# Kernel tuning notes

Measured on AMD Instinct MI355X. Metric: run time of the kernel, lower is better.

The kernel has to match this reference:

```python
"""Two-layer chunk-causal hybrid encoder trunk.

Layer 0 (even): one combined input projection feeds two parallel head groups,
  A = forgetting attention (FoX, data-dependent cumulative-sum logit bias, per-frame causal)
  B = chunked attention over own chunk + 8 previous chunks with a learned clipped relative-position bias;
  head outputs are concatenated into one output projection.
Layer 1 (odd): one combined input projection feeds
  C = stick-breaking attention (strictly causal, log-space stick-breaking weights)
  D = multi-head latent attention (low-rank q / kv compression, decoupled rotary key);
  concatenated into one output projection.
Every layer: pre-RMSNorm residual mixer, then pre-RMSNorm residual squared-ReLU MLP. Final RMSNorm.

Inputs: x (BATCH, SEQ, D_MODEL) float32, positions (BATCH, SEQ) int32 (stream frame index).
Output: (BATCH, SEQ, D_MODEL).
"""
import jax, jax.numpy as jnp
from jax import lax
import numpy as np

D_MODEL = 1024
BATCH = 4
SEQ = 4096
DEPTH = 2

CHUNK = 64
QBLOCK = 128
HEAD_DIM = 64
EPS = 1e-6
H_FOX = 8
H_CHK = 8
N_LEFT_CHUNKS = 8
BAND = (N_LEFT_CHUNKS + 1) * CHUNK
REL_CLIP = 256
N_REL = CHUNK - 1 + REL_CLIP + 1
FORGET_BIAS = 3.0
H_SB = 8
H_MLA = 8
Q_LORA = 384
KV_LORA = 256
NOPE_DIM = 64
ROPE_DIM = 32
V_DIM = 64
ROPE_THETA = 10000.0
D_FF = 4 * D_MODEL
N_EVEN = (DEPTH + 1) // 2
N_ODD = DEPTH // 2

W_FOX = H_FOX * HEAD_DIM
W_CHK = H_CHK * HEAD_DIM
W_SB = H_SB * HEAD_DIM
W_MLA = H_MLA * V_DIM
SPLIT_AB = [W_FOX, W_FOX, W_FOX, H_FOX, W_CHK, W_CHK, W_CHK]
SPLIT_CD = [W_SB, W_SB, W_SB, Q_LORA, KV_LORA, ROPE_DIM]
IN_AB = sum(SPLIT_AB)
IN_CD = sum(SPLIT_CD)
MIX_AB = W_FOX + W_CHK
MIX_CD = W_SB + W_MLA


def _split(h, sizes):
    return jnp.split(h, np.cumsum(sizes)[:-1].tolist(), axis=-1)


def rmsnorm(x, g):
    xf = x.astype(jnp.float32)
    y = xf * lax.rsqrt(jnp.mean(xf * xf, axis=-1, keepdims=True) + EPS)
    return (y * g.astype(jnp.float32)).astype(x.dtype)


def rope(x, positions):
    half = ROPE_DIM // 2
    inv_freq = ROPE_THETA ** (-jnp.arange(half, dtype=jnp.float32) / half)
    ang = positions.astype(jnp.float32)[..., None] * inv_freq
    cos = jnp.cos(ang)[:, :, None, :]
    sin = jnp.sin(ang)[:, :, None, :]
    x1 = x[..., :half].astype(jnp.float32)
    x2 = x[..., half:].astype(jnp.float32)
    out = jnp.concatenate([x1 * cos - x2 * sin, x2 * cos + x1 * sin], axis=-1)
    return out.astype(x.dtype)


def _sweep_query_blocks(block_fn, seq):
    out = lax.map(block_fn, jnp.arange(seq // QBLOCK))
    nb, b, qb, h, dv = out.shape
    return jnp.moveaxis(out, 0, 1).reshape(b, nb * qb, h, dv)


def fox_attention(q, k, v, log_f):
    seq = q.shape[1]
    scale = HEAD_DIM ** -0.5
    cum = jnp.transpose(jnp.cumsum(log_f, axis=1), (0, 2, 1))
    k_pos = jnp.arange(seq)

    def block(i):
        start = i * QBLOCK
        qb = lax.dynamic_slice_in_dim(q, start, QBLOCK, axis=1)
        cq = lax.dynamic_slice_in_dim(cum, start, QBLOCK, axis=2)
        q_pos = start + jnp.arange(QBLOCK)
        s = jnp.einsum('bqhd,bkhd->bhqk', qb, k).astype(jnp.float32) * scale
        s = s + cq[..., :, None] - cum[..., None, :]
        mask = k_pos[None, :] <= q_pos[:, None]
        p = jax.nn.softmax(jnp.where(mask, s, -jnp.inf), axis=-1)
        return jnp.einsum('bhqk,bkhd->bqhd', p.astype(v.dtype), v)

    return _sweep_query_blocks(block, seq)


def chunked_relpos_attention(q, k, v, rel_bias):
    b, seq, h, d = q.shape
    nc = seq // CHUNK
    left = N_LEFT_CHUNKS * CHUNK
    scale = HEAD_DIM ** -0.5

    def band(t):
        tp = jnp.pad(t, ((0, 0), (left, 0), (0, 0), (0, 0)))
        tp = tp.reshape(b, nc + N_LEFT_CHUNKS, CHUNK, h, d)
        return jnp.concatenate([tp[:, i:i + nc] for i in range(N_LEFT_CHUNKS + 1)], axis=2)

    kb, vb = band(k), band(v)
    qc = q.reshape(b, nc, CHUNK, h, d)
    rel = np.arange(CHUNK)[:, None] + left - np.arange(BAND)[None, :]
    rel_idx = np.clip(rel, -(CHUNK - 1), REL_CLIP) + (CHUNK - 1)
    bias = rel_bias[:, rel_idx].astype(jnp.float32)
    s = jnp.einsum('bcqhd,bckhd->bhcqk', qc, kb).astype(jnp.float32) * scale
    s = s + bias[None, :, None]
    key_abs = jnp.arange(nc)[:, None] * CHUNK - left + jnp.arange(BAND)[None, :]
    valid = (key_abs >= 0)[None, None, :, None, :]
    p = jax.nn.softmax(jnp.where(valid, s, -jnp.inf), axis=-1)
    out = jnp.einsum('bhcqk,bckhd->bcqhd', p.astype(v.dtype), vb)
    return out.reshape(b, seq, h, d)


def stick_breaking_attention(q, k, v):
    seq = q.shape[1]
    scale = HEAD_DIM ** -0.5
    k_pos = jnp.arange(seq)

    def block(i):
        start = i * QBLOCK
        qb = lax.dynamic_slice_in_dim(q, start, QBLOCK, axis=1)
        q_pos = start + jnp.arange(QBLOCK)
        z = jnp.einsum('bqhd,bkhd->bhqk', qb, k).astype(jnp.float32) * scale
        mask = k_pos[None, :] < q_pos[:, None]
        log_beta = jax.nn.log_sigmoid(z)
        log_keep = jnp.where(mask, jax.nn.log_sigmoid(-z), 0.0)
        suffix = lax.cumsum(log_keep, axis=3, reverse=True) - log_keep
        a = jnp.where(mask, jnp.exp(log_beta + suffix), 0.0)
        return jnp.einsum('bhqk,bkhd->bqhd', a.astype(v.dtype), v)

    return _sweep_query_blocks(block, seq)


def mla_attention(q_nope, q_rope, k_nope, k_rope, v):
    seq = q_nope.shape[1]
    scale = (NOPE_DIM + ROPE_DIM) ** -0.5
    k_chunk = jnp.arange(seq) // CHUNK

    def block(i):
        start = i * QBLOCK
        qn = lax.dynamic_slice_in_dim(q_nope, start, QBLOCK, axis=1)
        qr = lax.dynamic_slice_in_dim(q_rope, start, QBLOCK, axis=1)
        q_chunk = (start + jnp.arange(QBLOCK)) // CHUNK
        s = (jnp.einsum('bqhd,bkhd->bhqk', qn, k_nope)
             + jnp.einsum('bqhr,bkr->bhqk', qr, k_rope)).astype(jnp.float32) * scale
        mask = k_chunk[None, :] <= q_chunk[:, None]
        p = jax.nn.softmax(jnp.where(mask, s, -jnp.inf), axis=-1)
        return jnp.einsum('bhqk,bkhd->bqhd', p.astype(v.dtype), v)

    return _sweep_query_blocks(block, seq)


def even_mixer(h, w_in, b_forget, rel_bias, w_out):
    b, s, _ = h.shape
    qa, ka, va, fa, qb, kb, vb = _split(h @ w_in, SPLIT_AB)
    heads = lambda t, n: t.reshape(b, s, n, HEAD_DIM)
    log_f = jax.nn.log_sigmoid((fa + b_forget).astype(jnp.float32))
    o_a = fox_attention(heads(qa, H_FOX), heads(ka, H_FOX), heads(va, H_FOX), log_f)
    o_b = chunked_relpos_attention(heads(qb, H_CHK), heads(kb, H_CHK), heads(vb, H_CHK), rel_bias)
    o = jnp.concatenate([o_a.reshape(b, s, W_FOX), o_b.reshape(b, s, W_CHK)], axis=-1)
    return o @ w_out


def odd_mixer(h, positions, w_in, q_norm, kv_norm, w_uq, w_ukv, w_out):
    b, s, _ = h.shape
    qc, kc, vc, c_q, c_kv, k_r = _split(h @ w_in, SPLIT_CD)
    heads = lambda t, n, d: t.reshape(b, s, n, d)
    o_c = stick_breaking_attention(heads(qc, H_SB, HEAD_DIM), heads(kc, H_SB, HEAD_DIM), heads(vc, H_SB, HEAD_DIM))
    q_full = heads(rmsnorm(c_q, q_norm) @ w_uq, H_MLA, NOPE_DIM + ROPE_DIM)
    q_nope, q_rope = q_full[..., :NOPE_DIM], rope(q_full[..., NOPE_DIM:], positions)
    kv_full = heads(rmsnorm(c_kv, kv_norm) @ w_ukv, H_MLA, NOPE_DIM + V_DIM)
    k_nope, v_d = kv_full[..., :NOPE_DIM], kv_full[..., NOPE_DIM:]
    k_rope = rope(k_r[:, :, None, :], positions)[:, :, 0, :]
    o_d = mla_attention(q_nope, q_rope, k_nope, k_rope, v_d)
    o = jnp.concatenate([o_c.reshape(b, s, W_SB), o_d.reshape(b, s, W_MLA)], axis=-1)
    return o @ w_out


def squared_relu_mlp(h, w_up, w_down):
    return jnp.square(jax.nn.relu(h @ w_up)) @ w_down


def setup_inputs(seed: int = 0) -> dict:
    key = jax.random.key(seed)
    ks = jax.random.split(key, 20)
    nrm = lambda k, shape, fan_in: jax.random.normal(k, shape, jnp.float32) * fan_in ** -0.5
    gain = lambda k, shape: 1.0 + 0.05 * jax.random.normal(k, shape, jnp.float32)
    x = jax.random.normal(ks[0], (BATCH, SEQ, D_MODEL), jnp.float32)
    offset = jax.random.randint(ks[1], (BATCH, 1), 0, 100000, dtype=jnp.int32)
    positions = offset + jnp.arange(SEQ, dtype=jnp.int32)[None, :]
    return {
        "x": x,
        "positions": positions,
        "norm_mix": gain(ks[2], (DEPTH, D_MODEL)),
        "norm_mlp": gain(ks[3], (DEPTH, D_MODEL)),
        "norm_final": gain(ks[4], (D_MODEL,)),
        "w_in_ab": nrm(ks[5], (N_EVEN, D_MODEL, IN_AB), D_MODEL),
        "b_forget": FORGET_BIAS + 0.5 * jax.random.normal(ks[6], (N_EVEN, H_FOX), jnp.float32),
        "rel_bias": 0.2 * jax.random.normal(ks[7], (N_EVEN, H_CHK, N_REL), jnp.float32),
        "w_out_ab": nrm(ks[8], (N_EVEN, MIX_AB, D_MODEL), MIX_AB),
        "w_in_cd": nrm(ks[9], (N_ODD, D_MODEL, IN_CD), D_MODEL),
        "q_norm": gain(ks[10], (N_ODD, Q_LORA)),
        "kv_norm": gain(ks[11], (N_ODD, KV_LORA)),
        "w_uq": nrm(ks[12], (N_ODD, Q_LORA, H_MLA * (NOPE_DIM + ROPE_DIM)), Q_LORA),
        "w_ukv": nrm(ks[13], (N_ODD, KV_LORA, H_MLA * (NOPE_DIM + V_DIM)), KV_LORA),
        "w_out_cd": nrm(ks[14], (N_ODD, MIX_CD, D_MODEL), MIX_CD),
        "w_up": nrm(ks[15], (DEPTH, D_MODEL, D_FF), D_MODEL),
        "w_down": nrm(ks[16], (DEPTH, D_FF, D_MODEL), D_FF),
    }


def reference(x, positions, norm_mix, norm_mlp, norm_final, w_in_ab, b_forget, rel_bias, w_out_ab,
              w_in_cd, q_norm, kv_norm, w_uq, w_ukv, w_out_cd, w_up, w_down):
    for layer in range(DEPTH):
        h = rmsnorm(x, norm_mix[layer])
        if layer % 2 == 0:
            e = layer // 2
            x = x + even_mixer(h, w_in_ab[e], b_forget[e], rel_bias[e], w_out_ab[e])
        else:
            o = layer // 2
            x = x + odd_mixer(h, positions, w_in_cd[o], q_norm[o], kv_norm[o], w_uq[o], w_ukv[o], w_out_cd[o])
        x = x + squared_relu_mlp(rmsnorm(x, norm_mlp[layer]), w_up[layer], w_down[layer])
    return rmsnorm(x, norm_final)
```

## Files before the change

### kernel.hip

```cpp
#include <hip/hip_runtime.h>
#include <hip/hip_cooperative_groups.h>
#include <cstdio>
#include <cstdint>
#include <cmath>
namespace cg = cooperative_groups;
namespace pg8 {
#define PG8_LAS __attribute__((address_space(3)))
typedef unsigned short bf16_t;
typedef short bf16x8 __attribute__((ext_vector_type(8)));
typedef float f32x4 __attribute__((ext_vector_type(4)));
typedef unsigned u32x4 __attribute__((ext_vector_type(4)));
constexpr int BM = 256, BK = 64, HALF = 128, HTB = HALF * BK * 2  , STAGE_BYTES = 8 * HTB, NXCD = 8, WGM = 8;

__host__ __device__ __forceinline__ int lds_byte(int r, int c) { const int st = (r >> 4) * 2 + (c >> 5), rr = r & 15, cc = c & 31, ob = rr * 64 + cc * 2; return st * 1024 + (ob ^ (((ob >> 9) & 1) << 5)); }
__host__ __device__ __forceinline__ void stage_rc(int b, int& R, int& C) { const int st = b / 1024, sb = b % 1024, swz = sb ^ (((sb >> 9) & 1) << 5); R = (st >> 1) * 16 + swz / 64; C = (st & 1) * 32 + (swz % 64) / 2; }
__host__ __device__ __forceinline__ int perm32(int rho) { const int n = rho >> 4, i = rho & 15; return 8 * (i >> 2) + 4 * n + (i & 3); }

struct Unit { int pm, pn; };
struct Gemm { const bf16_t* A; const bf16_t* Bt; int M, N, K; };

struct StaticOrder {
    int nM, nN, nwg, G, c;
    __host__ __device__ void init(int M, int N, int G_, int c_) { nM = M / BM; nN = N / BM; nwg = nM * nN; G = G_; c = c_; }
    __host__ __device__ bool next(int i, Unit& u) const {
        const long L = (long)i * G + c; if (L >= nwg) return false;
        int wgid = (int)L; { const int q = nwg / NXCD, r = nwg % NXCD, xcd = wgid % NXCD, off = wgid / NXCD; wgid = (xcd < r ? xcd * (q + 1) : r * (q + 1) + (xcd - r) * q) + off; }
        const int nig = WGM * nN, gid = wgid / nig, fm = gid * WGM, gsz = (nM - fm) < WGM ? (nM - fm) : WGM;
        u.pm = fm + ((wgid % nig) % gsz); u.pn = (wgid % nig) / gsz; return true;
    }
    __device__ __forceinline__ void a_ready(const Unit&) const {}
    __device__ __forceinline__ void done(const Unit&) const {}
};

__device__ __forceinline__ unsigned cvt_pk_bf16(float lo, float hi) { unsigned r; asm volatile("v_cvt_pk_bf16_f32 %0, %1, %2" : "=v"(r) : "v"(lo), "v"(hi)); return r; }
template <class Epi, class Sched, bool ALIGN_EPI = false, bool SP2 = false>
__device__ __forceinline__ void gemm_phase(PG8_LAS unsigned char* lds, const Gemm g, const Sched& S, const Epi& E) {
    const int tid = threadIdx.x, wid = __builtin_amdgcn_readfirstlane(tid >> 6), lane = tid & 63, wr = wid >> 2, wc = wid & 3, fr = lane & 15, fq = lane >> 4;
    const int K = g.K, nt = K / BK;
    unsigned voffA[2], voffB[2];
#pragma unroll
    for (int i = 0; i < 2; ++i) { int R, C; stage_rc(tid * 16 + i * 8192, R, C); const int Rb = Epi::PERM ? ((R & ~31) + perm32(R & 31)) : R;
        voffA[i] = (unsigned)(R * K + C) * 2u; voffB[i] = (unsigned)(Rb * K + C) * 2u; }
    const size_t kstep = (size_t)(BK * 2);
    const size_t hstep = (size_t)HALF * K * 2;
    const size_t tstep = 2 * hstep;
    const unsigned ldsw = (unsigned)wid * 1024u;
    const int aoff = lds_byte(wr * 64 + fr, fq * 8), boff = lds_byte(wc * 32 + fr, fq * 8);
#define PG8_SA(b, h) (((b) * 2 + (h)) * HTB)
#define PG8_SB(b, h) ((4 + (b) * 2 + (h)) * HTB)
#define PG8_STAGE(bufoff, gbase, voff) do { _Pragma("unroll") for (int _i = 0; _i < 2; ++_i) \
        __builtin_amdgcn_global_load_lds((const unsigned*)((const char*)(gbase) + (voff)[_i]), (PG8_LAS unsigned*)(lds + (bufoff) + ldsw + _i * 8192), 16, 0, 0); } while (0)
#define PG8_LDA(dst, b, h) do { _Pragma("unroll") for (int m = 0; m < 4; ++m) _Pragma("unroll") for (int k = 0; k < 2; ++k) dst[m][k] = *(const PG8_LAS bf16x8*)(lds + PG8_SA(b, h) + aoff + m * 2048 + k * 1024); } while (0)
#define PG8_LDB(dst, b, h) do { _Pragma("unroll") for (int n = 0; n < 2; ++n) _Pragma("unroll") for (int k = 0; k < 2; ++k) dst[n][k] = *(const PG8_LAS bf16x8*)(lds + PG8_SB(b, h) + boff + n * 2048 + k * 1024); } while (0)
#define PG8_MMA(ai, bj, At, Bt) do { __builtin_amdgcn_s_setprio(1); _Pragma("unroll") for (int m = 0; m < 4; ++m) _Pragma("unroll") for (int n = 0; n < 2; ++n) _Pragma("unroll") for (int k = 0; k < 2; ++k) \
        acc[ai][bj][m][n] = __builtin_amdgcn_mfma_f32_16x16x32_bf16(Bt[n][k], At[m][k], acc[ai][bj][m][n], 0, 0, 0); __builtin_amdgcn_s_setprio(0); } while (0)
#define PG8_WAIT_V(n) asm volatile("s_waitcnt vmcnt(" #n ")" ::: "memory")
#define PG8_WAIT_L(n) asm volatile("s_waitcnt lgkmcnt(" #n ")" ::: "memory")
#define PG8_BAR __builtin_amdgcn_s_barrier()
#define PG8_SCHED __builtin_amdgcn_sched_barrier(0)
    Unit cur, nxt; int ui = 0;
    if (!S.next(0, cur)) return;
    f32x4 acc[2][2][4][2];
#pragma unroll
    for (int a = 0; a < 2; ++a)
#pragma unroll
        for (int b = 0; b < 2; ++b)
#pragma unroll
            for (int m = 0; m < 4; ++m)
#pragma unroll
                for (int n = 0; n < 2; ++n) acc[a][b][m][n] = (f32x4){0.f, 0.f, 0.f, 0.f};
    bf16x8 At[4][2], B0[2][2], B1[2][2];
    const char* cA = (const char*)g.A + (size_t)cur.pm * tstep; const char* cB = (const char*)g.Bt + (size_t)cur.pn * tstep;
    S.a_ready(cur);
    if constexpr (SP2) {
        PG8_STAGE(PG8_SB(0, 0), cB, voffB); PG8_STAGE(PG8_SB(0, 1), cB + hstep, voffB); PG8_STAGE(PG8_SA(0, 0), cA, voffA); PG8_STAGE(PG8_SA(0, 1), cA + hstep, voffA);
        if (wr == 1) PG8_BAR;
        PG8_WAIT_V(2); PG8_BAR;
        PG8_STAGE(PG8_SB(1, 0), cB + kstep, voffB); PG8_STAGE(PG8_SA(1, 0), cA + kstep, voffA); PG8_STAGE(PG8_SB(1, 1), cB + hstep + kstep, voffB);
        PG8_WAIT_V(6); PG8_BAR;
    } else {
        PG8_STAGE(PG8_SB(0, 0), cB, voffB); PG8_STAGE(PG8_SA(0, 0), cA, voffA); PG8_STAGE(PG8_SB(0, 1), cB + hstep, voffB); PG8_STAGE(PG8_SA(0, 1), cA + hstep, voffA);
        if (wr == 1) PG8_BAR;
        PG8_WAIT_V(4); PG8_BAR;
        PG8_STAGE(PG8_SB(1, 0), cB + kstep, voffB); PG8_STAGE(PG8_SA(1, 0), cA + kstep, voffA); PG8_STAGE(PG8_SB(1, 1), cB + hstep + kstep, voffB);
        PG8_WAIT_V(6); PG8_BAR;
    }
    for (;;) {
        const bool has_next = S.next(ui + 1, nxt);
        const char* nA = has_next ? (const char*)g.A + (size_t)nxt.pm * tstep : cA; const char* nB = has_next ? (const char*)g.Bt + (size_t)nxt.pn * tstep : cB;
        for (int t = 0; t < nt; t += 2) {
            const bool last = (t == nt - 2);
            const char* a1 = cA + (size_t)(t + 1) * kstep;
            const char* a2 = last ? nA : cA + (size_t)(t + 2) * kstep; const char* b2 = last ? nB : cB + (size_t)(t + 2) * kstep;
            const char* a3 = a2 + kstep; const char* b3 = b2 + kstep;
            if (last && has_next) S.a_ready(nxt);
            if constexpr (SP2) {
            PG8_LDB(B0, 0, 0); PG8_LDB(B1, 0, 1); PG8_SCHED; PG8_LDA(At, 0, 0); PG8_STAGE(PG8_SA(1, 1), a1 + hstep, voffA);
            PG8_WAIT_V(8); PG8_WAIT_L(0); PG8_BAR; PG8_MMA(0, 0, At, B0); PG8_MMA(0, 1, At, B1); PG8_BAR; PG8_SCHED;
            PG8_LDA(At, 0, 1); PG8_STAGE(PG8_SB(0, 0), b2, voffB); PG8_STAGE(PG8_SB(0, 1), b2 + hstep, voffB); PG8_STAGE(PG8_SA(0, 0), a2, voffA);
            PG8_WAIT_V(8); PG8_WAIT_L(0); PG8_BAR; PG8_MMA(1, 0, At, B0); PG8_MMA(1, 1, At, B1); PG8_BAR; PG8_SCHED;
            PG8_LDB(B0, 1, 0); PG8_LDB(B1, 1, 1); PG8_SCHED; PG8_LDA(At, 1, 0); PG8_STAGE(PG8_SA(0, 1), a2 + hstep, voffA);
            PG8_WAIT_V(8); PG8_WAIT_L(0); PG8_BAR; PG8_MMA(0, 0, At, B0); PG8_MMA(0, 1, At, B1); PG8_BAR; PG8_SCHED;
            PG8_LDA(At, 1, 1); PG8_STAGE(PG8_SB(1, 0), b3, voffB); PG8_STAGE(PG8_SB(1, 1), b3 + hstep, voffB); PG8_STAGE(PG8_SA(1, 0), a3, voffA);
            PG8_WAIT_V(8); PG8_WAIT_L(0); PG8_BAR; PG8_MMA(1, 0, At, B0); PG8_MMA(1, 1, At, B1); PG8_BAR; PG8_SCHED;
            } else {
            PG8_LDB(B0, 0, 0); PG8_SCHED; PG8_LDA(At, 0, 0); PG8_STAGE(PG8_SA(1, 1), a1 + hstep, voffA);
            PG8_WAIT_L(8); PG8_BAR; PG8_WAIT_L(0); PG8_MMA(0, 0, At, B0); PG8_BAR; PG8_SCHED;
            PG8_LDB(B1, 0, 1); PG8_STAGE(PG8_SB(0, 0), b2, voffB);
            PG8_BAR; PG8_WAIT_L(0); PG8_MMA(0, 1, At, B1); PG8_BAR;
            PG8_LDA(At, 0, 1); PG8_STAGE(PG8_SA(0, 0), a2, voffA);
            PG8_BAR; PG8_WAIT_L(0); PG8_MMA(1, 0, At, B0); PG8_BAR; PG8_SCHED;
            PG8_STAGE(PG8_SB(0, 1), b2 + hstep, voffB);
            PG8_WAIT_V(6); PG8_BAR; PG8_MMA(1, 1, At, B1); PG8_BAR;
            PG8_LDB(B0, 1, 0); PG8_SCHED; PG8_LDA(At, 1, 0); PG8_STAGE(PG8_SA(0, 1), a2 + hstep, voffA);
            PG8_WAIT_L(8); PG8_BAR; PG8_WAIT_L(0); PG8_MMA(0, 0, At, B0); PG8_BAR; PG8_SCHED;
            PG8_LDB(B1, 1, 1); PG8_STAGE(PG8_SB(1, 0), b3, voffB);
            PG8_BAR; PG8_WAIT_L(0); PG8_MMA(0, 1, At, B1); PG8_BAR;
            PG8_LDA(At, 1, 1); PG8_STAGE(PG8_SA(1, 0), a3, voffA);
            PG8_BAR; PG8_WAIT_L(0); PG8_MMA(1, 0, At, B0); PG8_BAR; PG8_SCHED;
            PG8_STAGE(PG8_SB(1, 1), b3 + hstep, voffB);
            PG8_WAIT_V(6); PG8_BAR; PG8_MMA(1, 1, At, B1); PG8_BAR;
            }
        }
        if constexpr (ALIGN_EPI) { if (wr == 0) PG8_BAR; }
        if constexpr (!Epi::AFTER_DRAIN) { E(acc, cur, wr, wc, fr, fq); S.done(cur); }
        if (!has_next) break;
#pragma unroll
        for (int a = 0; a < 2; ++a)
#pragma unroll
            for (int b = 0; b < 2; ++b)
#pragma unroll
                for (int m = 0; m < 4; ++m)
#pragma unroll
                    for (int n = 0; n < 2; ++n) acc[a][b][m][n] = (f32x4){0.f, 0.f, 0.f, 0.f};
        cur = nxt; cA = nA; cB = nB; ++ui;
        if constexpr (ALIGN_EPI) { if (wr == 1) PG8_BAR; }
    }
    PG8_WAIT_V(0);
    if constexpr (!ALIGN_EPI) { if (wr == 0) PG8_BAR; }
    PG8_BAR;
    if constexpr (Epi::AFTER_DRAIN) { E.fused(acc, cur, wr, wc, fr, fq, lds, wid, lane); S.done(cur); }
#undef PG8_SA
#undef PG8_SB
#undef PG8_STAGE
#undef PG8_LDA
#undef PG8_LDB
#undef PG8_MMA
#undef PG8_WAIT_V
#undef PG8_WAIT_L
#undef PG8_BAR
#undef PG8_SCHED
}
}

namespace pg8 {
template <int RELU2> struct EpiStore {
    static constexpr bool PERM = true, AFTER_DRAIN = false;
    bf16_t* O; int ldc;
    __device__ __forceinline__ void operator()(const f32x4 (&acc)[2][2][4][2], const Unit& u, int wr, int wc, int fr, int fq) const {
        const int row0 = u.pm * BM + wr * 64 + fr, col0 = u.pn * BM + wc * 32 + 8 * fq;
#pragma unroll
        for (int ai = 0; ai < 2; ++ai)
#pragma unroll
            for (int m = 0; m < 4; ++m) { bf16_t* rowp = O + (size_t)(row0 + ai * HALF + m * 16) * ldc + col0;
#pragma unroll
                for (int bj = 0; bj < 2; ++bj) { f32x4 v0 = acc[ai][bj][m][0], v1 = acc[ai][bj][m][1];
                    if (RELU2) {
#pragma unroll
                        for (int e = 0; e < 4; ++e) { const float a = fmaxf(v0[e], 0.f), b = fmaxf(v1[e], 0.f); v0[e] = a * a; v1[e] = b * b; } }
                    u32x4 w; w.x = cvt_pk_bf16(v0[0], v0[1]); w.y = cvt_pk_bf16(v0[2], v0[3]); w.z = cvt_pk_bf16(v1[0], v1[1]); w.w = cvt_pk_bf16(v1[2], v1[3]);
                    *(u32x4*)(rowp + bj * HALF) = w; } }
    }
};
struct EpiResid {
    static constexpr bool PERM = false, AFTER_DRAIN = false;
    const float* base; float* out; int ldc;
    __device__ __forceinline__ void operator()(const f32x4 (&acc)[2][2][4][2], const Unit& u, int wr, int wc, int fr, int fq) const {
        const int row0 = u.pm * BM + wr * 64 + fr, col0 = u.pn * BM + wc * 32 + 4 * fq;
#pragma unroll
        for (int ai = 0; ai < 2; ++ai)
#pragma unroll
            for (int m = 0; m < 4; ++m) { const size_t off = (size_t)(row0 + ai * HALF + m * 16) * ldc + col0;
#pragma unroll
                for (int bj = 0; bj < 2; ++bj)
#pragma unroll
                    for (int n = 0; n < 2; ++n) { const size_t o = off + bj * HALF + n * 16; const f32x4 bs = *(const f32x4*)(base + o); *(f32x4*)(out + o) = bs + acc[ai][bj][m][n]; } }
    }
};
struct EpiQRope {
    static constexpr bool PERM = false, AFTER_DRAIN = false;
    bf16_t* O; int ldc; const float* tab;
    __device__ __forceinline__ void operator()(const f32x4 (&acc)[2][2][4][2], const Unit& u, int wr, int wc, int fr, int fq) const {
        typedef unsigned u32x2 __attribute__((ext_vector_type(2)));
        const int row0 = u.pm * BM + wr * 64 + fr;
#pragma unroll
        for (int ai = 0; ai < 2; ++ai)
#pragma unroll
            for (int m = 0; m < 4; ++m) { const int row = row0 + ai * HALF + m * 16;
                const f32x4 cs = *(const f32x4*)(tab + (size_t)row * 32 + 4 * fq), sn = *(const f32x4*)(tab + (size_t)row * 32 + 16 + 4 * fq);
#pragma unroll
                for (int bj = 0; bj < 2; ++bj) { const int cgp = u.pn * BM + bj * HALF + wc * 32;
                    f32x4 x1 = acc[ai][bj][m][0], x2 = acc[ai][bj][m][1];
                    if ((cgp % 96) == 64) { const f32x4 o1 = x1 * cs - x2 * sn, o2 = x2 * cs + x1 * sn; x1 = o1; x2 = o2; }
                    bf16_t* op = O + (size_t)row * ldc + cgp + 4 * fq;
                    u32x2 w1, w2; w1.x = cvt_pk_bf16(x1[0], x1[1]); w1.y = cvt_pk_bf16(x1[2], x1[3]); w2.x = cvt_pk_bf16(x2[0], x2[1]); w2.y = cvt_pk_bf16(x2[2], x2[3]);
                    *(u32x2*)op = w1; *(u32x2*)(op + 16) = w2; }
                asm volatile("" ::: "memory"); }
    }
};
}

#define DI __device__ __forceinline__
#define LAS __attribute__((address_space(3)))
typedef unsigned short bf16_t;
typedef short bf16x8 __attribute__((ext_vector_type(8)));
typedef short s16x4 __attribute__((ext_vector_type(4)));
typedef float f32x4 __attribute__((ext_vector_type(4)));
typedef float f32x16 __attribute__((ext_vector_type(16)));
typedef unsigned u32x4 __attribute__((ext_vector_type(4)));
typedef unsigned u32x2 __attribute__((ext_vector_type(2)));

constexpr int BATCH = 4, SEQ = 4096, DM = 1024, MT = BATCH * SEQ, DFF = 4096;
constexpr int LD_AB = 3072, LD_CD = 2304, NSRC_AB = 3080, NSRC_CD = 2208;
constexpr int NWAVES = 8, NTHREADS = 512;
constexpr float LOG2E = 1.4426950408889634f, LN2 = 0.6931471805599453f, EPS = 1e-6f;
constexpr size_t MiB = 1u << 20;
constexpr size_t WS_WINAB = 0, WS_WOUTAB = 6 * MiB, WS_WINCD = 8 * MiB, WS_WUQ = 13 * MiB, WS_WUKV = 14 * MiB, WS_WOUTCD = 15 * MiB;
constexpr size_t WS_WUP0 = 17 * MiB, WS_WUP1 = 25 * MiB, WS_WDN0 = 33 * MiB, WS_WDN1 = 41 * MiB;
constexpr size_t WS_LOGF = 49 * MiB, WS_CUM = 49 * MiB + 512 * 1024, WS_TAB = 50 * MiB, WS_KR = 52 * MiB;
constexpr size_t WS_XN = 54 * MiB, WS_CQN = 54 * MiB, WS_CKVN = 66 * MiB, WS_O = 86 * MiB;
constexpr size_t WS_BIG = 118 * MiB, WS_QF = 190 * MiB, WS_KVF = 214 * MiB, WS_CTL = 246 * MiB, CTL_BYTES = 65536, WS_END = 247 * MiB;
constexpr int LDS_BYTES = 147456, MISC_OFF = 131072 + 320;

DI float bf2f(unsigned short v) { return __uint_as_float((unsigned)v << 16); }
DI unsigned pk2(float lo, float hi) { typedef float f2 __attribute__((ext_vector_type(2))); typedef __bf16 b2 __attribute__((ext_vector_type(2))); f2 v = {lo, hi}; b2 b = __builtin_convertvector(v, b2); return __builtin_bit_cast(unsigned, b); }
DI float wave_sum(float v) {
#pragma unroll
    for (int o = 1; o < 64; o <<= 1) v += __shfl_xor(v, o);
    return v;
}
DI float fexp2(float x) { return __builtin_amdgcn_exp2f(x); }
DI float flog2(float x) { return __builtin_amdgcn_logf(x); }

DI void transpose_item(const float* W, int K, int ldn, int src_col0, bf16_t* WT, int dst_row0, int nblk, LAS float* scr, int item, int lane) {
    const int kb = item / nblk, nb = item % nblk, k0 = 64 * kb, n0 = 32 * nb;
#pragma unroll 8
    for (int i = 0; i < 32; ++i) { const int kk = 2 * i + (lane >> 5); scr[kk * 33 + (lane & 31)] = W[(size_t)(k0 + kk) * ldn + src_col0 + n0 + (lane & 31)]; }
    asm volatile("s_waitcnt lgkmcnt(0)" ::: "memory");
    const int c = lane & 7;
#pragma unroll
    for (int j = 0; j < 4; ++j) { const int n = (lane >> 3) + 8 * j; const LAS float* s = scr + (8 * c) * 33 + n;
        u32x4 o; o.x = pk2(s[0 * 33], s[1 * 33]); o.y = pk2(s[2 * 33], s[3 * 33]); o.z = pk2(s[4 * 33], s[5 * 33]); o.w = pk2(s[6 * 33], s[7 * 33]);
        *(u32x4*)(WT + (size_t)(dst_row0 + n0 + n) * K + k0 + 8 * c) = o; }
    asm volatile("s_waitcnt lgkmcnt(0)" ::: "memory");
}

template <bool FA> DI void norm_rows_bf16(const float* src, const float* gain, bf16_t* dst, int gw, int ngw, int lane, const LAS float* wfaT, const float* b_forget, float* logf_out) {
    f32x4 g[4];
#pragma unroll
    for (int j = 0; j < 4; ++j) g[j] = ((const f32x4*)gain)[64 * j + lane];
    for (int row = gw; row < MT; row += ngw) {
        const f32x4* xr = (const f32x4*)(src + (size_t)row * DM) + lane;
        f32x4 v[4]; float s = 0.f;
#pragma unroll
        for (int j = 0; j < 4; ++j) { v[j] = xr[64 * j]; s += (v[j].x * v[j].x + v[j].y * v[j].y) + (v[j].z * v[j].z + v[j].w * v[j].w); }
        const float rstd = 1.0f / sqrtf(wave_sum(s) * (1.f / DM) + EPS);
#pragma unroll
        for (int j = 0; j < 4; ++j) v[j] = v[j] * rstd * g[j];
        unsigned long long* o8 = (unsigned long long*)(dst + (size_t)row * DM) + lane;
#pragma unroll
        for (int j = 0; j < 4; ++j) o8[64 * j] = (unsigned long long)pk2(v[j].x, v[j].y) | ((unsigned long long)pk2(v[j].z, v[j].w) << 32);
        if (FA) {
            float mine = 0.f;
#pragma unroll
            for (int jj = 0; jj < 8; ++jj) { float a = 0.f;
#pragma unroll
                for (int j = 0; j < 4; ++j) { const f32x4 w = *(const LAS f32x4*)(wfaT + jj * 1024 + 256 * j + 4 * lane); a += (v[j].x * w.x + v[j].y * w.y) + (v[j].z * w.z + v[j].w * w.w); }
                a = wave_sum(a); if (lane == jj) mine = a; }
            if (lane < 8) { const float t = mine + b_forget[lane]; const float ls = fminf(t, 0.f) - log1pf(expf(-fabsf(t))); logf_out[(size_t)row * 8 + lane] = ls; }
        }
    }
}
DI void norm_rows_f32(float* buf, const float* gain, int gw, int ngw, int lane) {
    f32x4 g[4];
#pragma unroll
    for (int j = 0; j < 4; ++j) g[j] = ((const f32x4*)gain)[64 * j + lane];
    for (int row = gw; row < MT; row += ngw) {
        f32x4* xr = (f32x4*)(buf + (size_t)row * DM) + lane;
        f32x4 v[4]; float s = 0.f;
#pragma unroll
        for (int j = 0; j < 4; ++j) { v[j] = xr[64 * j]; s += (v[j].x * v[j].x + v[j].y * v[j].y) + (v[j].z * v[j].z + v[j].w * v[j].w); }
        const float rstd = 1.0f / sqrtf(wave_sum(s) * (1.f / DM) + EPS);
#pragma unroll
        for (int j = 0; j < 4; ++j) xr[64 * j] = v[j] * rstd * g[j];
    }
}

DI void sincos_d(double a, float& sn, float& cs) {
    const double n = rint(a * 0.63661977236758134308);
    const double r = fma(-n, 1.5707963267948966192, a) - n * 6.123233995736766e-17;
    const double r2 = r * r;
    double sp = -2.5052108385441718775e-8; sp = sp * r2 + 2.7557319223985890653e-6; sp = sp * r2 - 1.9841269841269841270e-4; sp = sp * r2 + 8.3333333333333333333e-3; sp = sp * r2 - 1.6666666666666666667e-1; sp = r + r * r2 * sp;
    double cp = 2.0876756987868098979e-9; cp = cp * r2 - 2.7557319223985890653e-7; cp = cp * r2 + 2.4801587301587301587e-5; cp = cp * r2 - 1.3888888888888888889e-3; cp = cp * r2 + 4.1666666666666666667e-2; cp = cp * r2 - 0.5; cp = 1.0 + r2 * cp;
    const int q = (int)((long long)n & 3);
    const double s_ = (q == 0) ? sp : (q == 1) ? cp : (q == 2) ? -sp : -cp;
    const double c_ = (q == 0) ? cp : (q == 1) ? -sp : (q == 2) ? -cp : sp;
    sn = (float)s_; cs = (float)c_;
}
DI float inv_freq_f(int i) {
    float r = 1.0f;
    r = (i == 1) ? 0.56234132519034908f : r;
    r = (i == 2) ? 0.31622776601683794f : r;
    r = (i == 3) ? 0.17782794100389228f : r;
    r = (i == 4) ? 0.1f : r;
    r = (i == 5) ? 0.056234132519034911f : r;
    r = (i == 6) ? 0.031622776601683791f : r;
    r = (i == 7) ? 0.017782794100389229f : r;
    r = (i == 8) ? 0.01f : r;
    r = (i == 9) ? 0.0056234132519034910f : r;
    r = (i == 10) ? 0.0031622776601683794f : r;
    r = (i == 11) ? 0.0017782794100389228f : r;
    r = (i == 12) ? 0.001f : r;
    r = (i == 13) ? 0.00056234132519034907f : r;
    r = (i == 14) ? 0.00031622776601683794f : r;
    r = (i == 15) ? 0.00017782794100389227f : r;
    return r;
}
DI void mla_prep_rows(const bf16_t* PC, const int* pos, const float* q_norm, const float* kv_norm, bf16_t* cqn, bf16_t* ckvn, float* tab, bf16_t* KR, int gw, int ngw, int lane) {
    for (int row = gw; row < MT; row += ngw) {
        const bf16_t* pr = PC + (size_t)row * LD_CD;
        {
            float v[8]; float s = 0.f;
            if (lane < 48) { const u32x4 w = *(const u32x4*)(pr + 1536 + 8 * lane);
#pragma unroll
                for (int e = 0; e < 4; ++e) { v[2 * e] = __uint_as_float(w[e] << 16); v[2 * e + 1] = __uint_as_float(w[e] & 0xffff0000u); s += v[2 * e] * v[2 * e] + v[2 * e + 1] * v[2 * e + 1]; } }
            else {
#pragma unroll
                for (int e = 0; e < 8; ++e) v[e] = 0.f; }
            const float rstd = 1.0f / sqrtf(wave_sum(s) * (1.f / 384.f) + EPS);
            if (lane < 48) { const f32x4 g0 = *(const f32x4*)(q_norm + 8 * lane), g1 = *(const f32x4*)(q_norm + 8 * lane + 4);
                u32x4 o; o.x = pk2(v[0] * rstd * g0.x, v[1] * rstd * g0.y); o.y = pk2(v[2] * rstd * g0.z, v[3] * rstd * g0.w); o.z = pk2(v[4] * rstd * g1.x, v[5] * rstd * g1.y); o.w = pk2(v[6] * rstd * g1.z, v[7] * rstd * g1.w);
                *(u32x4*)(cqn + (size_t)row * 384 + 8 * lane) = o; }
        }
        {
            float v[8]; float s = 0.f;
            if (lane < 32) { const u32x4 w = *(const u32x4*)(pr + 1920 + 8 * lane);
#pragma unroll
                for (int e = 0; e < 4; ++e) { v[2 * e] = __uint_as_float(w[e] << 16); v[2 * e + 1] = __uint_as_float(w[e] & 0xffff0000u); s += v[2 * e] * v[2 * e] + v[2 * e + 1] * v[2 * e + 1]; } }
            else {
#pragma unroll
                for (int e = 0; e < 8; ++e) v[e] = 0.f; }
            const float rstd = 1.0f / sqrtf(wave_sum(s) * (1.f / 256.f) + EPS);
            if (lane < 32) { const f32x4 g0 = *(const f32x4*)(kv_norm + 8 * lane), g1 = *(const f32x4*)(kv_norm + 8 * lane + 4);
                u32x4 o; o.x = pk2(v[0] * rstd * g0.x, v[1] * rstd * g0.y); o.y = pk2(v[2] * rstd * g0.z, v[3] * rstd * g0.w); o.z = pk2(v[4] * rstd * g1.x, v[5] * rstd * g1.y); o.w = pk2(v[6] * rstd * g1.z, v[7] * rstd * g1.w);
                *(u32x4*)(ckvn + (size_t)row * 256 + 8 * lane) = o; }
        }
        if (lane < 16) {
            const float ang = (float)pos[row] * inv_freq_f(lane);
            float sn, cs; sincos_d((double)ang, sn, cs);
            tab[(size_t)row * 32 + lane] = cs; tab[(size_t)row * 32 + 16 + lane] = sn;
            const float x1 = bf2f(pr[2176 + lane]), x2 = bf2f(pr[2176 + 16 + lane]);
            KR[(size_t)row * 32 + lane] = (bf16_t)(pk2(x1 * cs - x2 * sn, 0.f) & 0xffffu);
            KR[(size_t)row * 32 + 16 + lane] = (bf16_t)(pk2(x2 * cs + x1 * sn, 0.f) & 0xffffu);
        }
    }
}

namespace att {
constexpr int KBUF = 13312, VBUF = 9216;
constexpr int OFF_K = 0, OFF_V = 2 * KBUF, OFF_C = OFF_V + 2 * VBUF, OFF_RB = OFF_C + 512, OFF_FLAG = OFF_RB + 1280, ATT_LDS = OFF_FLAG + 64;
DI f32x16 mfma(bf16x8 a, bf16x8 b, f32x16 c) { return __builtin_amdgcn_mfma_f32_32x32x16_bf16(a, b, c, 0, 0, 0); }
DI int crow(int i, int hh) { return (i & 3) + 8 * (i >> 2) + 4 * hh; }
DI bf16x8 packfrag(const f32x16& p, int s) { u32x4 w; w.x = pk2(p[8 * s], p[8 * s + 1]); w.y = pk2(p[8 * s + 2], p[8 * s + 3]); w.z = pk2(p[8 * s + 4], p[8 * s + 5]); w.w = pk2(p[8 * s + 6], p[8 * s + 7]); return __builtin_bit_cast(bf16x8, w); }
typedef short v4i16_t __attribute__((ext_vector_type(4)));
DI s16x4 vtr(const LAS unsigned char* p) { return __builtin_bit_cast(s16x4, __builtin_amdgcn_ds_read_tr16_b64_v4i16((LAS v4i16_t*)p)); }

struct Lane { int tid, lane, wid, r, hh, q4, p4, blk, srow, sch; };
DI Lane mklane() { Lane L; L.tid = threadIdx.x; L.lane = L.tid & 63; L.wid = __builtin_amdgcn_readfirstlane(L.tid >> 6); L.r = L.lane & 31; L.hh = L.lane >> 5;
    const int i16 = L.lane & 15; L.q4 = i16 >> 2; L.p4 = i16 & 3; L.blk = (L.lane >> 4) & 1; L.srow = L.tid >> 3; L.sch = L.tid & 7; return L; }

template <int NDS, int KSTRIDE> DI void qk_tile(f32x16& p0, f32x16& p1, const LAS unsigned char* Kb, const bf16x8* qf, const Lane& L) {
    const LAS unsigned char* ka = Kb + L.r * KSTRIDE + L.hh * 16;
#pragma unroll
    for (int i = 0; i < 16; ++i) { p0[i] = 0.f; p1[i] = 0.f; }
#pragma unroll
    for (int ds = 0; ds < NDS; ++ds) {
        const bf16x8 a0 = *(const LAS bf16x8*)(ka + ds * 32), a1 = *(const LAS bf16x8*)(ka + 32 * KSTRIDE + ds * 32);
        p0 = mfma(a0, qf[ds], p0); p1 = mfma(a1, qf[ds], p1); }
}
DI void pv_tile(f32x16& o0, f32x16& o1, const LAS unsigned char* Vb, const bf16x8 (&pf)[4], const Lane& L) {
    const LAS unsigned char* vb = Vb + (4 * L.hh + L.q4) * 144 + (16 * L.blk + 4 * L.p4) * 2;
#pragma unroll
    for (int f = 0; f < 4; ++f) { const LAS unsigned char* base = vb + (16 * f) * 144;
        { const s16x4 lo = vtr(base), hi = vtr(base + 8 * 144); const bf16x8 vf = __builtin_shufflevector(lo, hi, 0, 1, 2, 3, 4, 5, 6, 7); o0 = mfma(vf, pf[f], o0); }
        { const s16x4 lo = vtr(base + 64), hi = vtr(base + 8 * 144 + 64); const bf16x8 vf = __builtin_shufflevector(lo, hi, 0, 1, 2, 3, 4, 5, 6, 7); o1 = mfma(vf, pf[f], o1); } }
}
DI void online_softmax(f32x16& p0, f32x16& p1, float& m, float& l, f32x16& o0, f32x16& o1, bf16x8 (&pf)[4]) {
    float mt = fmaxf(p0[0], p1[0]);
#pragma unroll
    for (int i = 1; i < 16; ++i) mt = fmaxf(mt, fmaxf(p0[i], p1[i]));
    mt = fmaxf(mt, __shfl_xor(mt, 32));
    const float mn = fmaxf(m, mt), alpha = fexp2(m - mn); m = mn;
    float rs = 0.f;
#pragma unroll
    for (int i = 0; i < 16; ++i) { p0[i] = fexp2(p0[i] - mn); p1[i] = fexp2(p1[i] - mn); rs += p0[i] + p1[i]; }
    l = l * alpha + rs;
#pragma unroll
    for (int i = 0; i < 16; ++i) { o0[i] *= alpha; o1[i] *= alpha; }
    pf[0] = packfrag(p0, 0); pf[1] = packfrag(p0, 1); pf[2] = packfrag(p1, 0); pf[3] = packfrag(p1, 1);
}
DI void store_o(bf16_t* orow, const f32x16& o0, const f32x16& o1, float inv, int hh) {
#pragma unroll
    for (int g = 0; g < 4; ++g) {
        u32x2 w0, w1; w0.x = pk2(o0[4 * g] * inv, o0[4 * g + 1] * inv); w0.y = pk2(o0[4 * g + 2] * inv, o0[4 * g + 3] * inv);
        w1.x = pk2(o1[4 * g] * inv, o1[4 * g + 1] * inv); w1.y = pk2(o1[4 * g + 2] * inv, o1[4 * g + 3] * inv);
        *(u32x2*)(orow + 8 * g + 4 * hh) = w0; *(u32x2*)(orow + 32 + 8 * g + 4 * hh) = w1; }
}

DI void fox_unit(LAS unsigned char* lds, const bf16_t* PA, const float* cum, bf16_t* O, int b, int h, int qb) {
    const Lane L = mklane();
    const size_t rowbase = (size_t)b * SEQ;
    const int q0 = qb * 256, q0w = q0 + L.wid * 32, myq = q0w + L.r;
    const bf16_t* Qp = PA + (rowbase + myq) * LD_AB + h * 64;
    const bf16_t* Kp = PA + rowbase * LD_AB + 512 + h * 64;
    const bf16_t* Vp = Kp + 512;
    const float* cumh = cum + (size_t)(b * 8 + h) * SEQ;
    bf16x8 qf[4];
#pragma unroll
    for (int ds = 0; ds < 4; ++ds) qf[ds] = *(const bf16x8*)(Qp + 16 * ds + 8 * L.hh);
    const float cq2 = cumh[myq] * LOG2E, c1 = 0.125f * LOG2E;
    const int NT = (q0 + 256) / 64;
    float m = -INFINITY, l = 0.f; f32x16 o0, o1;
#pragma unroll
    for (int i = 0; i < 16; ++i) { o0[i] = 0.f; o1[i] = 0.f; }
    u32x4 kreg, vreg; float creg = 0.f;
#define FOX_LOAD(t) do { kreg = *(const u32x4*)(Kp + (size_t)((t) * 64 + L.srow) * LD_AB + L.sch * 8); vreg = *(const u32x4*)(Vp + (size_t)((t) * 64 + L.srow) * LD_AB + L.sch * 8); \
        if (L.tid < 64) creg = cumh[(t) * 64 + L.tid] * (-LOG2E); } while (0)
#define FOX_WRITE(bf) do { *(LAS u32x4*)(lds + OFF_K + (bf) * KBUF + L.srow * 144 + L.sch * 16) = kreg; *(LAS u32x4*)(lds + OFF_V + (bf) * VBUF + L.srow * 144 + L.sch * 16) = vreg; \
        if (L.tid < 64) *(LAS float*)(lds + OFF_C + (bf) * 256 + L.tid * 4) = creg; } while (0)
    FOX_LOAD(0); FOX_WRITE(0); __syncthreads();
    for (int t = 0; t < NT; ++t) {
        if (t + 1 < NT) FOX_LOAD(t + 1);
        const int k0 = t * 64, bf = t & 1;
        if (k0 <= q0w + 31) {
            f32x16 p0, p1;
            qk_tile<4, 144>(p0, p1, lds + OFF_K + bf * KBUF, qf, L);
            const LAS unsigned char* Cb = lds + OFF_C + bf * 256;
#pragma unroll
            for (int g = 0; g < 4; ++g) { const f32x4 ca = *(const LAS f32x4*)(Cb + (8 * g + 4 * L.hh) * 4), cb = *(const LAS f32x4*)(Cb + (32 + 8 * g + 4 * L.hh) * 4);
#pragma unroll
                for (int e = 0; e < 4; ++e) { p0[4 * g + e] = fmaf(p0[4 * g + e], c1, cq2 + ca[e]); p1[4 * g + e] = fmaf(p1[4 * g + e], c1, cq2 + cb[e]); } }
            if (k0 + 63 > q0w) {
#pragma unroll
                for (int i = 0; i < 16; ++i) { const int key = k0 + crow(i, L.hh); if (key > myq) p0[i] = -INFINITY; if (key + 32 > myq) p1[i] = -INFINITY; } }
            bf16x8 pf[4];
            online_softmax(p0, p1, m, l, o0, o1, pf);
            pv_tile(o0, o1, lds + OFF_V + bf * VBUF, pf, L);
        }
        if (t + 1 < NT) FOX_WRITE((t + 1) & 1);
        __syncthreads();
    }
#undef FOX_LOAD
#undef FOX_WRITE
    const float lt = l + __shfl_xor(l, 32);
    store_o(O + (rowbase + myq) * DM + h * 64, o0, o1, 1.0f / lt, L.hh);
}

DI void chk_unit(LAS unsigned char* lds, const bf16_t* PA, const float* rel_bias, bf16_t* O, int b, int h, int g4) {
    const Lane L = mklane();
    const size_t rowbase = (size_t)b * SEQ;
    const int cw = 4 * g4 + (L.wid >> 1), myq = 64 * cw + 32 * (L.wid & 1) + L.r;
    const bf16_t* Qp = PA + (rowbase + myq) * LD_AB + 1536 + h * 64;
    const bf16_t* Kp = PA + rowbase * LD_AB + 2048 + h * 64;
    const bf16_t* Vp = Kp + 512;
    bf16x8 qf[4];
#pragma unroll
    for (int ds = 0; ds < 4; ++ds) qf[ds] = *(const bf16x8*)(Qp + 16 * ds + 8 * L.hh);
    const float c1 = 0.125f * LOG2E;
    const int c_lo = (4 * g4 - 8) > 0 ? (4 * g4 - 8) : 0, NT = 4 * g4 + 4 - c_lo;
    LAS float* rb = (LAS float*)(lds + OFF_RB);
    if (L.tid < 320) rb[L.tid] = rel_bias[h * 320 + L.tid] * LOG2E;
    float m = -INFINITY, l = 0.f; f32x16 o0, o1;
#pragma unroll
    for (int i = 0; i < 16; ++i) { o0[i] = 0.f; o1[i] = 0.f; }
    u32x4 kreg, vreg;
#define CHK_LOAD(t) do { kreg = *(const u32x4*)(Kp + (size_t)((c_lo + (t)) * 64 + L.srow) * LD_AB + L.sch * 8); vreg = *(const u32x4*)(Vp + (size_t)((c_lo + (t)) * 64 + L.srow) * LD_AB + L.sch * 8); } while (0)
#define CHK_WRITE(bf) do { *(LAS u32x4*)(lds + OFF_K + (bf) * KBUF + L.srow * 144 + L.sch * 16) = kreg; *(LAS u32x4*)(lds + OFF_V + (bf) * VBUF + L.srow * 144 + L.sch * 16) = vreg; } while (0)
    CHK_LOAD(0); CHK_WRITE(0); __syncthreads();
    for (int t = 0; t < NT; ++t) {
        if (t + 1 < NT) CHK_LOAD(t + 1);
        const int kc = c_lo + t, bf = t & 1;
        if (kc >= cw - 8 && kc <= cw) {
            f32x16 p0, p1;
            qk_tile<4, 144>(p0, p1, lds + OFF_K + bf * KBUF, qf, L);
            if (cw - kc >= 5) { const float bb = rb[319];
#pragma unroll
                for (int i = 0; i < 16; ++i) { p0[i] = fmaf(p0[i], c1, bb); p1[i] = fmaf(p1[i], c1, bb); } }
            else {
#pragma unroll
                for (int i = 0; i < 16; ++i) { const int rel = myq - (64 * kc + crow(i, L.hh));
                    const int i0 = (rel < 256 ? rel : 256) + 63, i1 = (rel - 32 < 256 ? rel - 32 : 256) + 63;
                    p0[i] = fmaf(p0[i], c1, rb[i0]); p1[i] = fmaf(p1[i], c1, rb[i1]); } }
            bf16x8 pf[4];
            online_softmax(p0, p1, m, l, o0, o1, pf);
            pv_tile(o0, o1, lds + OFF_V + bf * VBUF, pf, L);
        }
        if (t + 1 < NT) CHK_WRITE((t + 1) & 1);
        __syncthreads();
    }
#undef CHK_LOAD
#undef CHK_WRITE
    const float lt = l + __shfl_xor(l, 32);
    store_o(O + (rowbase + myq) * DM + 512 + h * 64, o0, o1, 1.0f / lt, L.hh);
}

DI void mla_unit(LAS unsigned char* lds, const bf16_t* QF, const bf16_t* KVF, const bf16_t* KR, bf16_t* O, int b, int h, int qb) {
    const Lane L = mklane();
    const size_t rowbase = (size_t)b * SEQ;
    const int cw = 4 * qb + (L.wid >> 1), myq = 64 * cw + 32 * (L.wid & 1) + L.r;
    const bf16_t* Qp = QF + (rowbase + myq) * 768 + h * 96;
    const bf16_t* Kp = KVF + rowbase * 1024 + h * 128;
    const bf16_t* Vp = Kp + 64;
    const bf16_t* Rp = KR + rowbase * 32;
    bf16x8 qf[6];
#pragma unroll
    for (int ds = 0; ds < 6; ++ds) qf[ds] = *(const bf16x8*)(Qp + 16 * ds + 8 * L.hh);
    const float c1 = 0.10206207261596577f * LOG2E;
    const int NT = 4 * qb + 4;
    float m = -INFINITY, l = 0.f; f32x16 o0, o1;
#pragma unroll
    for (int i = 0; i < 16; ++i) { o0[i] = 0.f; o1[i] = 0.f; }
    u32x4 kreg, vreg, rreg;
#define MLA_LOAD(t) do { kreg = *(const u32x4*)(Kp + (size_t)((t) * 64 + L.srow) * 1024 + L.sch * 8); vreg = *(const u32x4*)(Vp + (size_t)((t) * 64 + L.srow) * 1024 + L.sch * 8); \
        if (L.tid < 256) rreg = *(const u32x4*)(Rp + (size_t)((t) * 64 + (L.tid >> 2)) * 32 + (L.tid & 3) * 8); } while (0)
#define MLA_WRITE(bf) do { *(LAS u32x4*)(lds + OFF_K + (bf) * KBUF + L.srow * 208 + L.sch * 16) = kreg; *(LAS u32x4*)(lds + OFF_V + (bf) * VBUF + L.srow * 144 + L.sch * 16) = vreg; \
        if (L.tid < 256) *(LAS u32x4*)(lds + OFF_K + (bf) * KBUF + (L.tid >> 2) * 208 + 128 + (L.tid & 3) * 16) = rreg; } while (0)
    MLA_LOAD(0); MLA_WRITE(0); __syncthreads();
    for (int t = 0; t < NT; ++t) {
        if (t + 1 < NT) MLA_LOAD(t + 1);
        const int bf = t & 1;
        if (t <= cw) {
            f32x16 p0, p1;
            qk_tile<6, 208>(p0, p1, lds + OFF_K + bf * KBUF, qf, L);
#pragma unroll
            for (int i = 0; i < 16; ++i) { p0[i] *= c1; p1[i] *= c1; }
            bf16x8 pf[4];
            online_softmax(p0, p1, m, l, o0, o1, pf);
            pv_tile(o0, o1, lds + OFF_V + bf * VBUF, pf, L);
        }
        if (t + 1 < NT) MLA_WRITE((t + 1) & 1);
        __syncthreads();
    }
#undef MLA_LOAD
#undef MLA_WRITE
    const float lt = l + __shfl_xor(l, 32);
    store_o(O + (rowbase + myq) * DM + 512 + h * 64, o0, o1, 1.0f / lt, L.hh);
}

DI void sb_sub(f32x16& p, float& R, int keybase, int myq, int hh, bool need_mask) {
    float lk[16], lb[16];
#pragma unroll
    for (int i = 0; i < 16; ++i) {
        const float z = p[i] * 0.125f, u = fexp2(-fabsf(z) * LOG2E), sp = fmaxf(z, 0.f) + flog2(1.0f + u) * LN2;
        const bool valid = !need_mask || (keybase + crow(i, hh)) < myq;
        lk[i] = valid ? -sp : 0.f; lb[i] = valid ? (z - sp) : -INFINITY; }
    float G[4], Gp[4];
#pragma unroll
    for (int g = 0; g < 4; ++g) { G[g] = (lk[4 * g] + lk[4 * g + 1]) + (lk[4 * g + 2] + lk[4 * g + 3]); Gp[g] = __shfl_xor(G[g], 32); }
    float acc = R;
#pragma unroll
    for (int g = 3; g >= 0; --g) {
        const float s3 = hh ? acc : acc + Gp[g];
        acc += G[g] + Gp[g];
        const float s2 = s3 + lk[4 * g + 3], s1 = s2 + lk[4 * g + 2], s0 = s1 + lk[4 * g + 1];
        p[4 * g + 3] = fexp2((lb[4 * g + 3] + s3) * LOG2E); p[4 * g + 2] = fexp2((lb[4 * g + 2] + s2) * LOG2E);
        p[4 * g + 1] = fexp2((lb[4 * g + 1] + s1) * LOG2E); p[4 * g] = fexp2((lb[4 * g] + s0) * LOG2E); }
    R = acc;
}
DI void sb_unit(LAS unsigned char* lds, const bf16_t* PC, bf16_t* O, int b, int h, int qb) {
    const Lane L = mklane();
    const size_t rowbase = (size_t)b * SEQ;
    const int q0 = qb * 256, q0w = q0 + L.wid * 32, myq = q0w + L.r;
    const bf16_t* Qp = PC + (rowbase + myq) * LD_CD + h * 64;
    const bf16_t* Kp = PC + rowbase * LD_CD + 512 + h * 64;
    const bf16_t* Vp = Kp + 512;
    bf16x8 qf[4];
#pragma unroll
    for (int ds = 0; ds < 4; ++ds) qf[ds] = *(const bf16x8*)(Qp + 16 * ds + 8 * L.hh);
    const int NT = (q0 + 256) / 64;
    float R = 0.f; f32x16 o0, o1;
#pragma unroll
    for (int i = 0; i < 16; ++i) { o0[i] = 0.f; o1[i] = 0.f; }
    bool seen = false;
    LAS int* flags = (LAS int*)(lds + OFF_FLAG);
    u32x4 kreg, vreg;
#define SB_LOAD(t) do { kreg = *(const u32x4*)(Kp + (size_t)((t) * 64 + L.srow) * LD_CD + L.sch * 8); vreg = *(const u32x4*)(Vp + (size_t)((t) * 64 + L.srow) * LD_CD + L.sch * 8); } while (0)
#define SB_WRITE(bf) do { *(LAS u32x4*)(lds + OFF_K + (bf) * KBUF + L.srow * 144 + L.sch * 16) = kreg; *(LAS u32x4*)(lds + OFF_V + (bf) * VBUF + L.srow * 144 + L.sch * 16) = vreg; } while (0)
    SB_LOAD(NT - 1); SB_WRITE(0); __syncthreads();
    for (int it = 0; it < NT; ++it) {
        const int t = NT - 1 - it, k0 = t * 64, bf = it & 1;
        if (t > 0) SB_LOAD(t - 1);
        bool done = false;
        if (k0 <= q0w + 31) {
            done = seen && __all(R < -110.0f);
            if (!done) {
                f32x16 p0, p1;
                qk_tile<4, 144>(p0, p1, lds + OFF_K + bf * KBUF, qf, L);
                const bool nm = (k0 + 63 >= q0w);
                sb_sub(p1, R, k0 + 32, myq, L.hh, nm);
                sb_sub(p0, R, k0, myq, L.hh, nm);
                bf16x8 pf[4];
                pf[0] = packfrag(p0, 0); pf[1] = packfrag(p0, 1); pf[2] = packfrag(p1, 0); pf[3] = packfrag(p1, 1);
                pv_tile(o0, o1, lds + OFF_V + bf * VBUF, pf, L);
                seen = true;
                done = __all(R < -110.0f);
            }
        }
        if (L.lane == 0) flags[(it & 1) * 8 + L.wid] = done ? 1 : 0;
        if (t > 0) SB_WRITE((it + 1) & 1);
        __syncthreads();
        int alld = 1;
#pragma unroll
        for (int w = 0; w < 8; ++w) alld &= flags[(it & 1) * 8 + w];
        if (alld) break;
    }
#undef SB_LOAD
#undef SB_WRITE
    store_o(O + (rowbase + myq) * DM + h * 64, o0, o1, 1.0f, L.hh);
    __syncthreads();
}
}

#define XB_TMO      128
#define XB_XCNT(j)  (256  + 64 * (j))
#define XB_XSUB(j)  (1280 + 64 * (j))
#define XB_XGEN(j)  (2304 + 64 * (j))
#define XB_TOP      3328
#define XB_TOPGEN   3392
#define XCD_BAR_WORDS 3456
#define XB_SPIN_CAP (1u << 18)

__device__ __forceinline__ unsigned xb_ld(unsigned* p)              { return __hip_atomic_load(p, __ATOMIC_RELAXED, __HIP_MEMORY_SCOPE_AGENT); }
__device__ __forceinline__ unsigned xb_add(unsigned* p, unsigned v) { return __hip_atomic_fetch_add(p, v, __ATOMIC_RELAXED, __HIP_MEMORY_SCOPE_AGENT); }
__device__ __forceinline__ unsigned xb_xcc_id() { return (unsigned)__builtin_amdgcn_s_getreg((3 << 11) | 20) & 0xFu; }
#define XB_SPIN(cond, bar) do { unsigned _sp = 0; while (cond) { __builtin_amdgcn_s_sleep(1); \
    if ((++_sp & 255u) == 0u) { if (xb_ld(&(bar)[XB_TMO])) break; if (_sp > XB_SPIN_CAP) { atomicAdd(&(bar)[XB_TMO], 1u); break; } } } } while (0)

struct XcdBarrier {
    unsigned* bar; unsigned x;
    volatile LAS unsigned* st;
};

__device__ __forceinline__ XcdBarrier xcd_barrier_post(unsigned* bar, volatile LAS unsigned* st) {
    XcdBarrier b; b.bar = bar; b.x = xb_xcc_id(); b.st = st;
    if (threadIdx.x == 0) (void)xb_add(&bar[XB_XCNT(b.x)], 1u);
    return b;
}
__device__ __forceinline__ void xcd_barrier_complete(unsigned* bar, unsigned x, unsigned& nloc, unsigned& nx) {
    const unsigned G = gridDim.x * gridDim.y * gridDim.z;
    unsigned sum, cnt, mine, sp = 0u;
    for (;;) {
        sum = 0u; cnt = 0u; mine = 0u;
#pragma unroll
        for (unsigned j = 0; j < 16; ++j) { const unsigned c = xb_ld(&bar[XB_XCNT(j)]); sum += c; cnt += (c > 0u) ? 1u : 0u; mine = (j == x) ? c : mine; }
        if (sum == G) break;
        __builtin_amdgcn_s_sleep(1);
        if ((++sp & 255u) == 0u) { if (xb_ld(&bar[XB_TMO])) break; if (sp > XB_SPIN_CAP) { atomicAdd(&bar[XB_TMO], 1u); break; } }
    }
    nloc = mine > 0u ? mine : 1u; nx = cnt > 0u ? cnt : 1u;
}

__device__ __forceinline__ void xcd_barrier(const XcdBarrier& b) {
    asm volatile("s_waitcnt vmcnt(0)" ::: "memory");
    __syncthreads();
    if (threadIdx.x == 0) {
        unsigned* bar = b.bar;
        __builtin_amdgcn_s_waitcnt(0);
        unsigned nloc = b.st[0], nx = b.st[1];
        if (nloc == 0u) { xcd_barrier_complete(bar, b.x, nloc, nx); b.st[0] = nloc; b.st[1] = nx; }
        const unsigned old = xb_add(&bar[XB_XSUB(b.x)], 1u);
        const unsigned gen = old / nloc;
        if (old + 1u == (gen + 1u) * nloc) {
            __builtin_amdgcn_fence(__ATOMIC_RELEASE, "agent");
            asm volatile("s_waitcnt vmcnt(0)" ::: "memory");
            const unsigned og = xb_add(&bar[XB_TOP], 1u);
            const unsigned tg = og / nx;
            if (og + 1u == (tg + 1u) * nx) xb_add(&bar[XB_TOPGEN], 1u);
            else XB_SPIN(xb_ld(&bar[XB_TOPGEN]) == tg, bar);
            __builtin_amdgcn_fence(__ATOMIC_ACQUIRE, "agent");
            xb_add(&bar[XB_XGEN(b.x)], 1u);
            asm volatile("s_waitcnt vmcnt(0)" ::: "memory");
        } else {
            XB_SPIN(xb_ld(&bar[XB_XGEN(b.x)]) == gen, bar);
            __builtin_amdgcn_fence(__ATOMIC_ACQUIRE, "agent");
            asm volatile("s_waitcnt vmcnt(0)" ::: "memory");
        }
    }
    __syncthreads();
}

struct Params {
    const float* x; const int* pos; const float* norm_mix; const float* norm_mlp; const float* norm_final;
    const float* w_in_ab; const float* b_forget; const float* rel_bias; const float* w_out_ab;
    const float* w_in_cd; const float* q_norm; const float* kv_norm; const float* w_uq; const float* w_ukv; const float* w_out_cd;
    const float* w_up; const float* w_down;
    float* out; unsigned char* ws; int ph_lo, ph_hi, coop, pad;
};
constexpr int N_PHASES = 17;

__global__ void __launch_bounds__(NTHREADS) fwd_kernel(Params P) {
    extern __shared__ __attribute__((aligned(16))) unsigned char lds_raw[];
    LAS unsigned char* lds = (LAS unsigned char*)lds_raw;
    const int tid = threadIdx.x, lane = tid & 63, wave = __builtin_amdgcn_readfirstlane(tid >> 6);
    const int G = gridDim.x, bx = blockIdx.x;
    const int vcu = (G % 8 == 0) ? (bx % 8) * (G / 8) + bx / 8 : bx;
    const int gw = vcu * NWAVES + wave, ngw = G * NWAVES;
    unsigned char* ws = P.ws;
    bf16_t* WinAB = (bf16_t*)(ws + WS_WINAB); bf16_t* WoutAB = (bf16_t*)(ws + WS_WOUTAB); bf16_t* WinCD = (bf16_t*)(ws + WS_WINCD);
    bf16_t* Wuq = (bf16_t*)(ws + WS_WUQ); bf16_t* Wukv = (bf16_t*)(ws + WS_WUKV); bf16_t* WoutCD = (bf16_t*)(ws + WS_WOUTCD);
    bf16_t* Wup0 = (bf16_t*)(ws + WS_WUP0); bf16_t* Wup1 = (bf16_t*)(ws + WS_WUP1); bf16_t* Wdn0 = (bf16_t*)(ws + WS_WDN0); bf16_t* Wdn1 = (bf16_t*)(ws + WS_WDN1);
    float* LOGF = (float*)(ws + WS_LOGF); float* CUM = (float*)(ws + WS_CUM); float* TAB = (float*)(ws + WS_TAB); bf16_t* KR = (bf16_t*)(ws + WS_KR);
    bf16_t* XN = (bf16_t*)(ws + WS_XN); bf16_t* CQN = (bf16_t*)(ws + WS_CQN); bf16_t* CKVN = (bf16_t*)(ws + WS_CKVN); bf16_t* OB = (bf16_t*)(ws + WS_O);
    bf16_t* BIG = (bf16_t*)(ws + WS_BIG); bf16_t* QF = (bf16_t*)(ws + WS_QF); bf16_t* KVF = (bf16_t*)(ws + WS_KVF);
    cg::grid_group grid = cg::this_grid();
    volatile LAS unsigned* MISC = (volatile LAS unsigned*)(lds + MISC_OFF);
    if (tid < 32) MISC[tid] = 0u;
    __syncthreads();
    XcdBarrier bar; bar.bar = (unsigned*)(ws + WS_CTL); bar.x = 0; bar.st = nullptr;
    if (P.coop) bar = xcd_barrier_post((unsigned*)(ws + WS_CTL), MISC + 8);
    const int lo = P.ph_lo, hi = P.ph_hi;
#ifndef PHMASK
#define PHMASK 0x1ffff
#endif
#define IN(k) (((PHMASK >> (k)) & 1) && lo <= (k) && (k) < hi)
#ifndef REPMASK
#define REPMASK 0
#endif
#define REP(k) ((REPMASK >> (k)) & 1)
#define SEAM(k) do { if (P.coop && (k) + 1 < hi) { if (P.coop == 2) grid.sync(); else xcd_barrier(bar); } } while (0)

    if (IN(0)) {
        LAS float* scr = (LAS float*)(lds + wave * 8704);
        for (int it = gw; ; it += ngw) {
            int r = it; bool hit = false;
#define TR(W, K, LDN, C0, NC, WT, R0) if (!hit) { const int n_it = ((K) / 64) * ((NC) / 32); if (r < n_it) { transpose_item((W), (K), (LDN), (C0), (WT), (R0), (NC) / 32, scr, r, lane); hit = true; } else r -= n_it; }
            TR(P.w_in_ab, 1024, NSRC_AB, 0, 1536, WinAB, 0)
            TR(P.w_in_ab, 1024, NSRC_AB, 1544, 1536, WinAB, 1536)
            TR(P.w_out_ab, 1024, 1024, 0, 1024, WoutAB, 0)
            TR(P.w_in_cd, 1024, NSRC_CD, 0, NSRC_CD, WinCD, 0)
            TR(P.w_uq, 384, 768, 0, 768, Wuq, 0)
            TR(P.w_ukv, 256, 1024, 0, 1024, Wukv, 0)
            TR(P.w_out_cd, 1024, 1024, 0, 1024, WoutCD, 0)
            TR(P.w_up, 1024, 4096, 0, 4096, Wup0, 0)
            TR(P.w_up + (size_t)1024 * 4096, 1024, 4096, 0, 4096, Wup1, 0)
            TR(P.w_down, 4096, 1024, 0, 1024, Wdn0, 0)
            TR(P.w_down + (size_t)4096 * 1024, 4096, 1024, 0, 1024, Wdn1, 0)
#undef TR
            if (!hit) break;
        }
        for (int i = (vcu * NTHREADS + tid); i < 96 * 1024 / 8; i += G * NTHREADS) ((u32x4*)(WinCD + (size_t)2208 * 1024))[i] = (u32x4){0u, 0u, 0u, 0u};
        __syncthreads();
        LAS float* wfaT = (LAS float*)lds;
        for (int i = tid; i < 8192; i += NTHREADS) { const int k = i >> 3, j = i & 7; wfaT[j * 1024 + k] = P.w_in_ab[(size_t)k * NSRC_AB + 1536 + j]; }
        __syncthreads();
        norm_rows_bf16<true>(P.x, P.norm_mix, XN, gw, ngw, lane, wfaT, P.b_forget, LOGF);
        __syncthreads();
        SEAM(0);
    }
    if (IN(1)) {
        if (vcu < 32) {
            const int b = vcu >> 3, h = vcu & 7; LAS float* sc = (LAS float*)lds;
            float v[8]; float run = 0.f;
#pragma unroll
            for (int e = 0; e < 8; ++e) { run += LOGF[((size_t)b * SEQ + tid * 8 + e) * 8 + h]; v[e] = run; }
            sc[tid] = run; __syncthreads();
            for (int off = 1; off < NTHREADS; off <<= 1) { const float add = (tid >= off) ? sc[tid - off] : 0.f; __syncthreads(); sc[tid] += add; __syncthreads(); }
            const float base = sc[tid] - run;
#pragma unroll
            for (int e = 0; e < 8; ++e) CUM[(size_t)(b * 8 + h) * SEQ + tid * 8 + e] = base + v[e];
            __syncthreads();
        }
        pg8::Gemm g{XN, WinAB, MT, LD_AB, DM}; pg8::StaticOrder S; S.init(MT, LD_AB, G, bx);
        pg8::EpiStore<0> E{BIG, LD_AB};
        pg8::gemm_phase<pg8::EpiStore<0>, pg8::StaticOrder, true, true>(lds, g, S, E);
        SEAM(1);
    }
    if (IN(2)) {
        const int bh = vcu >> 3, s = vcu & 7, b = bh >> 3, h = bh & 7;
        {
            att::fox_unit(lds, BIG, CUM, OB, b, h, 15 - s);
            att::fox_unit(lds, BIG, CUM, OB, b, h, s);
            att::chk_unit(lds, BIG, P.rel_bias, OB, b, h, 2 * s);
            att::chk_unit(lds, BIG, P.rel_bias, OB, b, h, 2 * s + 1);
        }
        SEAM(2);
    }
    if (IN(3)) {
        pg8::Gemm g{OB, WoutAB, MT, DM, DM}; pg8::StaticOrder S; S.init(MT, DM, G, bx);
        pg8::EpiResid E{P.x, P.out, DM};
        pg8::gemm_phase<pg8::EpiResid, pg8::StaticOrder, true, true>(lds, g, S, E);
        SEAM(3);
    }
    if (IN(4)) { norm_rows_bf16<false>(P.out, P.norm_mlp, XN, gw, ngw, lane, nullptr, nullptr, nullptr); SEAM(4); }
    if (IN(5)) {
        pg8::Gemm g{XN, Wup0, MT, DFF, DM}; pg8::StaticOrder S; S.init(MT, DFF, G, bx);
        pg8::EpiStore<1> E{BIG, DFF};
        pg8::gemm_phase<pg8::EpiStore<1>, pg8::StaticOrder, true, true>(lds, g, S, E);
        SEAM(5);
    }
    if (IN(6)) {
        pg8::Gemm g{BIG, Wdn0, MT, DM, DFF}; pg8::StaticOrder S; S.init(MT, DM, G, bx);
        pg8::EpiResid E{P.out, P.out, DM};
        pg8::gemm_phase<pg8::EpiResid, pg8::StaticOrder, true, true>(lds, g, S, E);
        SEAM(6);
    }
    if (IN(7)) { norm_rows_bf16<false>(P.out, P.norm_mix + DM, XN, gw, ngw, lane, nullptr, nullptr, nullptr); SEAM(7); }
    if (IN(8)) {
        pg8::Gemm g{XN, WinCD, MT, LD_CD, DM}; pg8::StaticOrder S; S.init(MT, LD_CD, G, bx);
        pg8::EpiStore<0> E{BIG, LD_CD};
        pg8::gemm_phase<pg8::EpiStore<0>, pg8::StaticOrder, true, true>(lds, g, S, E);
        SEAM(8);
    }
    if (IN(9)) { mla_prep_rows(BIG, P.pos, P.q_norm, P.kv_norm, CQN, CKVN, TAB, KR, gw, ngw, lane); SEAM(9); }
    if (IN(10)) {
#ifndef P10SEL
#define P10SEL 3
#endif
        if (P10SEL & 1) { pg8::Gemm g{CQN, Wuq, MT, 768, 384 + P.pad};     pg8::StaticOrder S; S.init(MT, 768, G, bx);
          pg8::EpiQRope E{QF, 768, TAB};
          pg8::gemm_phase<pg8::EpiQRope, pg8::StaticOrder, true, true>(lds, g, S, E); }
        if (P10SEL & 2) { pg8::Gemm g{CKVN, Wukv, MT, 1024, 256 + P.pad}; pg8::StaticOrder S; S.init(MT, 1024, G, bx);
          pg8::EpiStore<0> E{KVF, 1024};
          pg8::gemm_phase<pg8::EpiStore<0>, pg8::StaticOrder, true, true>(lds, g, S, E); }
        SEAM(10);
    }
    if (IN(11)) {
        const int bh = vcu >> 3, s = vcu & 7, b = bh >> 3, h = bh & 7;
        {
            att::mla_unit(lds, QF, KVF, KR, OB, b, h, 15 - s);
            att::mla_unit(lds, QF, KVF, KR, OB, b, h, s);
            att::sb_unit(lds, BIG, OB, b, h, 15 - s);
            att::sb_unit(lds, BIG, OB, b, h, s);
        }
        SEAM(11);
    }
    if (IN(12)) {
        pg8::Gemm g{OB, WoutCD, MT, DM, DM}; pg8::StaticOrder S; S.init(MT, DM, G, bx);
        pg8::EpiResid E{P.out, P.out, DM};
        pg8::gemm_phase<pg8::EpiResid, pg8::StaticOrder, true, true>(lds, g, S, E);
        SEAM(12);
    }
    if (IN(13)) { norm_rows_bf16<false>(P.out, P.norm_mlp + DM, XN, gw, ngw, lane, nullptr, nullptr, nullptr); SEAM(13); }
    if (IN(14)) {
        pg8::Gemm g{XN, Wup1, MT, DFF, DM}; pg8::StaticOrder S; S.init(MT, DFF, G, bx);
        pg8::EpiStore<1> E{BIG, DFF};
        pg8::gemm_phase<pg8::EpiStore<1>, pg8::StaticOrder, true, true>(lds, g, S, E);
        SEAM(14);
    }
    if (IN(15)) {
        pg8::Gemm g{BIG, Wdn1, MT, DM, DFF}; pg8::StaticOrder S; S.init(MT, DM, G, bx);
        pg8::EpiResid E{P.out, P.out, DM};
        pg8::gemm_phase<pg8::EpiResid, pg8::StaticOrder, true, true>(lds, g, S, E);
        SEAM(15);
    }
    if (IN(16)) { norm_rows_f32(P.out, P.norm_final, gw, ngw, lane); }
#undef IN
#undef SEAM
}

#ifndef MK_MULTI_LAUNCH
#define MK_MULTI_LAUNCH 0
#endif
extern "C" void kernel_launch(void* const* d_in, const int* in_sizes, int n_in, void* d_out, int out_size, void* d_ws, size_t ws_size, hipStream_t stream) {
    static int grid = 0;
    if (grid == 0) {
        if (n_in != 17 || out_size != MT * DM || ws_size < WS_END) { fprintf(stderr, "kernel_launch: unexpected problem (n_in %d out %d ws %zu)\n", n_in, out_size, ws_size); grid = -1; return; }
        int dev = 0, cus = 0, per_cu = 0;
        hipGetDevice(&dev); hipDeviceGetAttribute(&cus, hipDeviceAttributeMultiprocessorCount, dev);
        if (hipFuncSetAttribute((const void*)fwd_kernel, hipFuncAttributeMaxDynamicSharedMemorySize, LDS_BYTES) != hipSuccess) { fprintf(stderr, "kernel_launch: hipFuncSetAttribute failed\n"); grid = -1; return; }
        if (hipOccupancyMaxActiveBlocksPerMultiprocessor(&per_cu, (const void*)fwd_kernel, NTHREADS, LDS_BYTES) != hipSuccess || per_cu < 1) { fprintf(stderr, "kernel_launch: occupancy query says %d\n", per_cu); per_cu = 1; }
        (void)hipGetLastError();
        grid = cus;
        if (grid != 256) fprintf(stderr, "kernel_launch: note: %d CUs\n", grid);
    }
    if (grid < 0) return;
    Params p{};
    p.x = (const float*)d_in[0]; p.pos = (const int*)d_in[1]; p.norm_mix = (const float*)d_in[2]; p.norm_mlp = (const float*)d_in[3]; p.norm_final = (const float*)d_in[4];
    p.w_in_ab = (const float*)d_in[5]; p.b_forget = (const float*)d_in[6]; p.rel_bias = (const float*)d_in[7]; p.w_out_ab = (const float*)d_in[8];
    p.w_in_cd = (const float*)d_in[9]; p.q_norm = (const float*)d_in[10]; p.kv_norm = (const float*)d_in[11]; p.w_uq = (const float*)d_in[12]; p.w_ukv = (const float*)d_in[13]; p.w_out_cd = (const float*)d_in[14];
    p.w_up = (const float*)d_in[15]; p.w_down = (const float*)d_in[16];
    p.out = (float*)d_out; p.ws = (unsigned char*)d_ws;
#if MK_MULTI_LAUNCH
    for (int ph = 0; ph < N_PHASES; ++ph) {
        p.ph_lo = ph; p.ph_hi = ph + 1; p.coop = 0;
        hipLaunchKernelGGL(fwd_kernel, dim3(grid), dim3(NTHREADS), LDS_BYTES, stream, p);
        if (REP(ph)) hipLaunchKernelGGL(fwd_kernel, dim3(grid), dim3(NTHREADS), LDS_BYTES, stream, p);
    }
#else
    p.ph_lo = 0; p.ph_hi = N_PHASES; p.coop = 1;
    if (hipMemsetAsync((char*)d_ws + WS_CTL, 0, CTL_BYTES, stream) != hipSuccess) { fprintf(stderr, "kernel_launch: hipMemsetAsync failed\n"); return; }
    void* args[] = {&p};
    hipError_t e = hipLaunchCooperativeKernel((const void*)fwd_kernel, dim3(grid), dim3(NTHREADS), args, LDS_BYTES, stream);
    if (e != hipSuccess) fprintf(stderr, "cooperative launch failed: %s (grid %d)\n", hipGetErrorString(e), grid);
#endif
}
```

Baseline: 1.352 ms.

## Fuse RMSNorms into GEMM epilogues, fold gains into weights, and skip decayed FoX tiles

```diff
diff --git a/kernel.hip b/kernel.hip
--- a/kernel.hip
+++ b/kernel.hip
@@ -154,22 +154,54 @@
 }
 
 namespace pg8 {
-template <int RELU2> struct EpiStore {
+template <int RELU2, int SCALE = 0> struct EpiStore {
     static constexpr bool PERM = true, AFTER_DRAIN = false;
-    bf16_t* O; int ldc;
+    bf16_t* O; int ldc; const PG8_LAS float* rstd; mutable int cnt;
     __device__ __forceinline__ void operator()(const f32x4 (&acc)[2][2][4][2], const Unit& u, int wr, int wc, int fr, int fq) const {
         const int row0 = u.pm * BM + wr * 64 + fr, col0 = u.pn * BM + wc * 32 + 8 * fq;
 #pragma unroll
         for (int ai = 0; ai < 2; ++ai)
 #pragma unroll
-            for (int m = 0; m < 4; ++m) { bf16_t* rowp = O + (size_t)(row0 + ai * HALF + m * 16) * ldc + col0;
-#pragma unroll
-                for (int bj = 0; bj < 2; ++bj) { f32x4 v0 = acc[ai][bj][m][0], v1 = acc[ai][bj][m][1];
+            for (int m = 0; m < 4; ++m) { const int row = row0 + ai * HALF + m * 16; bf16_t* rowp = O + (size_t)row * ldc + col0;
+                float rs = 1.f;
+                if (SCALE) rs = rstd[cnt * 256 + wr * 64 + fr + ai * HALF + m * 16];
+#pragma unroll
+                for (int bj = 0; bj < 2; ++bj) { f32x4 v0 = acc[ai][bj][m][0] * rs, v1 = acc[ai][bj][m][1] * rs;
                     if (RELU2) {
 #pragma unroll
                         for (int e = 0; e < 4; ++e) { const float a = fmaxf(v0[e], 0.f), b = fmaxf(v1[e], 0.f); v0[e] = a * a; v1[e] = b * b; } }
                     u32x4 w; w.x = cvt_pk_bf16(v0[0], v0[1]); w.y = cvt_pk_bf16(v0[2], v0[3]); w.z = cvt_pk_bf16(v1[0], v1[1]); w.w = cvt_pk_bf16(v1[2], v1[3]);
                     *(u32x4*)(rowp + bj * HALF) = w; } }
+        if (SCALE) ++cnt;
+    }
+};
+
+struct EpiStoreAB {
+    static constexpr bool PERM = true, AFTER_DRAIN = false;
+    bf16_t* O; int ldc; unsigned* kn2;
+    __device__ __forceinline__ void operator()(const f32x4 (&acc)[2][2][4][2], const Unit& u, int wr, int wc, int fr, int fq) const {
+        const int row0 = u.pm * BM + wr * 64 + fr, col0 = u.pn * BM + wc * 32 + 8 * fq;
+#pragma unroll
+        for (int ai = 0; ai < 2; ++ai)
+#pragma unroll
+            for (int m = 0; m < 4; ++m) { bf16_t* rowp = O + (size_t)(row0 + ai * HALF + m * 16) * ldc + col0;
+#pragma unroll
+                for (int bj = 0; bj < 2; ++bj) { const f32x4 v0 = acc[ai][bj][m][0], v1 = acc[ai][bj][m][1];
+                    u32x4 w; w.x = cvt_pk_bf16(v0[0], v0[1]); w.y = cvt_pk_bf16(v0[2], v0[3]); w.z = cvt_pk_bf16(v1[0], v1[1]); w.w = cvt_pk_bf16(v1[2], v1[3]);
+                    *(u32x4*)(rowp + bj * HALF) = w; } }
+        if (u.pn == 2 || u.pn == 3) {
+#pragma unroll
+            for (int bj = 0; bj < 2; ++bj) { float mx = 0.f;
+#pragma unroll
+                for (int ai = 0; ai < 2; ++ai)
+#pragma unroll
+                    for (int m = 0; m < 4; ++m) { const f32x4 v0 = acc[ai][bj][m][0], v1 = acc[ai][bj][m][1];
+                        float s = ((v0[0] * v0[0] + v0[1] * v0[1]) + (v0[2] * v0[2] + v0[3] * v0[3])) + ((v1[0] * v1[0] + v1[1] * v1[1]) + (v1[2] * v1[2] + v1[3] * v1[3]));
+                        s += __shfl_xor(s, 16); s += __shfl_xor(s, 32); mx = fmaxf(mx, s); }
+                mx = fmaxf(mx, __shfl_xor(mx, 1)); mx = fmaxf(mx, __shfl_xor(mx, 2)); mx = fmaxf(mx, __shfl_xor(mx, 4)); mx = fmaxf(mx, __shfl_xor(mx, 8));
+                const int colb = u.pn * BM + bj * HALF + wc * 32 - 512, head = colb >> 6, half = (colb >> 5) & 1, b = u.pm >> 4;
+                if (fr == 0 && fq == 0) atomicMax(kn2 + ((b * 8 + head) * 2 + half), __float_as_uint(mx * 1.02f)); }
+        }
     }
 };
 struct EpiResid {
@@ -185,6 +217,27 @@
                 for (int bj = 0; bj < 2; ++bj)
 #pragma unroll
                     for (int n = 0; n < 2; ++n) { const size_t o = off + bj * HALF + n * 16; const f32x4 bs = *(const f32x4*)(base + o); *(f32x4*)(out + o) = bs + acc[ai][bj][m][n]; } }
+    }
+};
+
+struct EpiResidN {
+    static constexpr bool PERM = false, AFTER_DRAIN = false;
+    const float* base; float* out; bf16_t* xn; float* ssq; int ldc;
+    __device__ __forceinline__ void operator()(const f32x4 (&acc)[2][2][4][2], const Unit& u, int wr, int wc, int fr, int fq) const {
+        typedef unsigned u32x2 __attribute__((ext_vector_type(2)));
+        const int row0 = u.pm * BM + wr * 64 + fr, col0 = u.pn * BM + wc * 32 + 4 * fq;
+#pragma unroll
+        for (int ai = 0; ai < 2; ++ai)
+#pragma unroll
+            for (int m = 0; m < 4; ++m) { const int row = row0 + ai * HALF + m * 16; const size_t off = (size_t)row * ldc + col0; float s = 0.f;
+#pragma unroll
+                for (int bj = 0; bj < 2; ++bj)
+#pragma unroll
+                    for (int n = 0; n < 2; ++n) { const size_t o = off + bj * HALF + n * 16; const f32x4 v = *(const f32x4*)(base + o) + acc[ai][bj][m][n]; *(f32x4*)(out + o) = v;
+                        u32x2 w; w.x = cvt_pk_bf16(v[0], v[1]); w.y = cvt_pk_bf16(v[2], v[3]); *(u32x2*)(xn + o) = w;
+                        s += (v[0] * v[0] + v[1] * v[1]) + (v[2] * v[2] + v[3] * v[3]); }
+                s += __shfl_xor(s, 16); s += __shfl_xor(s, 32);
+                if (fq == 0) ssq[(size_t)row * 16 + u.pn * 4 + wc] = s; }
     }
 };
 struct EpiQRope {
@@ -227,9 +280,9 @@
 constexpr size_t MiB = 1u << 20;
 constexpr size_t WS_WINAB = 0, WS_WOUTAB = 6 * MiB, WS_WINCD = 8 * MiB, WS_WUQ = 13 * MiB, WS_WUKV = 14 * MiB, WS_WOUTCD = 15 * MiB;
 constexpr size_t WS_WUP0 = 17 * MiB, WS_WUP1 = 25 * MiB, WS_WDN0 = 33 * MiB, WS_WDN1 = 41 * MiB;
-constexpr size_t WS_LOGF = 49 * MiB, WS_CUM = 49 * MiB + 512 * 1024, WS_TAB = 50 * MiB, WS_KR = 52 * MiB;
+constexpr size_t WS_LOGF = 49 * MiB, WS_CUM = 49 * MiB + 512 * 1024, WS_TAB = 50 * MiB, WS_KR = 52 * MiB, WS_SSQ = 53 * MiB;
 constexpr size_t WS_XN = 54 * MiB, WS_CQN = 54 * MiB, WS_CKVN = 66 * MiB, WS_O = 86 * MiB;
-constexpr size_t WS_BIG = 118 * MiB, WS_QF = 190 * MiB, WS_KVF = 214 * MiB, WS_CTL = 246 * MiB, CTL_BYTES = 65536, WS_END = 247 * MiB;
+constexpr size_t WS_BIG = 118 * MiB, WS_QF = 190 * MiB, WS_KVF = 214 * MiB, WS_CTL = 246 * MiB, CTL_BYTES = 65536, CTL_KN2 = 32768, WS_END = 247 * MiB;
 constexpr int LDS_BYTES = 147456, MISC_OFF = 131072 + 320;
 
 DI float bf2f(unsigned short v) { return __uint_as_float((unsigned)v << 16); }
@@ -242,10 +295,16 @@
 DI float fexp2(float x) { return __builtin_amdgcn_exp2f(x); }
 DI float flog2(float x) { return __builtin_amdgcn_logf(x); }
 
-DI void transpose_item(const float* W, int K, int ldn, int src_col0, bf16_t* WT, int dst_row0, int nblk, LAS float* scr, int item, int lane) {
+DI void transpose_item(const float* W, int K, int ldn, int src_col0, bf16_t* WT, int dst_row0, int nblk, LAS float* scr, int item, int lane, const float* gain) {
     const int kb = item / nblk, nb = item % nblk, k0 = 64 * kb, n0 = 32 * nb;
-#pragma unroll 8
-    for (int i = 0; i < 32; ++i) { const int kk = 2 * i + (lane >> 5); scr[kk * 33 + (lane & 31)] = W[(size_t)(k0 + kk) * ldn + src_col0 + n0 + (lane & 31)]; }
+    float wv[32];
+#pragma unroll
+    for (int i = 0; i < 32; ++i) { const int kk = 2 * i + (lane >> 5); wv[i] = W[(size_t)(k0 + kk) * ldn + src_col0 + n0 + (lane & 31)]; }
+    if (gain) {
+#pragma unroll
+        for (int i = 0; i < 32; ++i) wv[i] *= gain[k0 + 2 * i + (lane >> 5)]; }
+#pragma unroll
+    for (int i = 0; i < 32; ++i) { const int kk = 2 * i + (lane >> 5); scr[kk * 33 + (lane & 31)] = wv[i]; }
     asm volatile("s_waitcnt lgkmcnt(0)" ::: "memory");
     const int c = lane & 7;
 #pragma unroll
@@ -255,29 +314,49 @@
     asm volatile("s_waitcnt lgkmcnt(0)" ::: "memory");
 }
 
-template <bool FA> DI void norm_rows_bf16(const float* src, const float* gain, bf16_t* dst, int gw, int ngw, int lane, const LAS float* wfaT, const float* b_forget, float* logf_out) {
+DI void sincos_d(double a, float& sn, float& cs);
+DI float inv_freq_f(int i);
+template <bool FA> DI void norm_rows_bf16(const float* src, const float* gain, bf16_t* dst, int gw, int ngw, int lane, const LAS float* wfaT, const float* b_forget, float* logf_out, const int* pos, float* tab) {
     f32x4 g[4];
 #pragma unroll
     for (int j = 0; j < 4; ++j) g[j] = ((const f32x4*)gain)[64 * j + lane];
+    f32x4 nx[4];
+    if (gw < MT) {
+#pragma unroll
+        for (int j = 0; j < 4; ++j) nx[j] = ((const f32x4*)(src + (size_t)gw * DM) + lane)[64 * j]; }
     for (int row = gw; row < MT; row += ngw) {
-        const f32x4* xr = (const f32x4*)(src + (size_t)row * DM) + lane;
         f32x4 v[4]; float s = 0.f;
 #pragma unroll
-        for (int j = 0; j < 4; ++j) { v[j] = xr[64 * j]; s += (v[j].x * v[j].x + v[j].y * v[j].y) + (v[j].z * v[j].z + v[j].w * v[j].w); }
+        for (int j = 0; j < 4; ++j) v[j] = nx[j];
+        if (row + ngw < MT) {
+#pragma unroll
+            for (int j = 0; j < 4; ++j) nx[j] = ((const f32x4*)(src + (size_t)(row + ngw) * DM) + lane)[64 * j]; }
+#pragma unroll
+        for (int j = 0; j < 4; ++j) { s += (v[j].x * v[j].x + v[j].y * v[j].y) + (v[j].z * v[j].z + v[j].w * v[j].w); v[j] = v[j] * g[j]; }
+        float a8[8];
+        if (FA) {
+#pragma unroll
+            for (int jj = 0; jj < 8; ++jj) { float a = 0.f;
+#pragma unroll
+                for (int j = 0; j < 4; ++j) { const f32x4 w = *(const LAS f32x4*)(wfaT + jj * 1024 + 256 * j + 4 * lane); a += (v[j].x * w.x + v[j].y * w.y) + (v[j].z * w.z + v[j].w * w.w); }
+                a8[jj] = a; }
+        }
         const float rstd = 1.0f / sqrtf(wave_sum(s) * (1.f / DM) + EPS);
-#pragma unroll
-        for (int j = 0; j < 4; ++j) v[j] = v[j] * rstd * g[j];
         unsigned long long* o8 = (unsigned long long*)(dst + (size_t)row * DM) + lane;
 #pragma unroll
-        for (int j = 0; j < 4; ++j) o8[64 * j] = (unsigned long long)pk2(v[j].x, v[j].y) | ((unsigned long long)pk2(v[j].z, v[j].w) << 32);
+        for (int j = 0; j < 4; ++j) { const f32x4 y = v[j] * rstd; o8[64 * j] = (unsigned long long)pk2(y.x, y.y) | ((unsigned long long)pk2(y.z, y.w) << 32); }
         if (FA) {
-            float mine = 0.f;
-#pragma unroll
-            for (int jj = 0; jj < 8; ++jj) { float a = 0.f;
-#pragma unroll
-                for (int j = 0; j < 4; ++j) { const f32x4 w = *(const LAS f32x4*)(wfaT + jj * 1024 + 256 * j + 4 * lane); a += (v[j].x * w.x + v[j].y * w.y) + (v[j].z * w.z + v[j].w * w.w); }
-                a = wave_sum(a); if (lane == jj) mine = a; }
-            if (lane < 8) { const float t = mine + b_forget[lane]; const float ls = fminf(t, 0.f) - log1pf(expf(-fabsf(t))); logf_out[(size_t)row * 8 + lane] = ls; }
+            float b4[4], c2[2], d;
+            { const bool up = (lane & 32) != 0;
+#pragma unroll
+              for (int i = 0; i < 4; ++i) { const float keep = up ? a8[i + 4] : a8[i], send = up ? a8[i] : a8[i + 4]; b4[i] = keep + __shfl_xor(send, 32); } }
+            { const bool up = (lane & 16) != 0;
+#pragma unroll
+              for (int i = 0; i < 2; ++i) { const float keep = up ? b4[i + 2] : b4[i], send = up ? b4[i] : b4[i + 2]; c2[i] = keep + __shfl_xor(send, 16); } }
+            { const bool up = (lane & 8) != 0; const float keep = up ? c2[1] : c2[0], send = up ? c2[0] : c2[1]; d = keep + __shfl_xor(send, 8); }
+            d += __shfl_xor(d, 4); d += __shfl_xor(d, 2); d += __shfl_xor(d, 1);
+            if ((lane & 7) == 0) { const int j = lane >> 3; const float t = d * rstd + b_forget[j]; const float ls = fminf(t, 0.f) - log1pf(expf(-fabsf(t))); logf_out[(size_t)row * 8 + j] = ls; }
+            if (lane < 16) { const float ang = (float)pos[row] * inv_freq_f(lane); float sn, cs; sincos_d((double)ang, sn, cs); tab[(size_t)row * 32 + lane] = cs; tab[(size_t)row * 32 + 16 + lane] = sn; }
         }
     }
 }
@@ -356,9 +435,7 @@
                 *(u32x4*)(ckvn + (size_t)row * 256 + 8 * lane) = o; }
         }
         if (lane < 16) {
-            const float ang = (float)pos[row] * inv_freq_f(lane);
-            float sn, cs; sincos_d((double)ang, sn, cs);
-            tab[(size_t)row * 32 + lane] = cs; tab[(size_t)row * 32 + 16 + lane] = sn;
+            const float cs = tab[(size_t)row * 32 + lane], sn = tab[(size_t)row * 32 + 16 + lane];
             const float x1 = bf2f(pr[2176 + lane]), x2 = bf2f(pr[2176 + 16 + lane]);
             KR[(size_t)row * 32 + lane] = (bf16_t)(pk2(x1 * cs - x2 * sn, 0.f) & 0xffffu);
             KR[(size_t)row * 32 + 16 + lane] = (bf16_t)(pk2(x2 * cs + x1 * sn, 0.f) & 0xffffu);
@@ -400,13 +477,15 @@
 #pragma unroll
     for (int i = 1; i < 16; ++i) mt = fmaxf(mt, fmaxf(p0[i], p1[i]));
     mt = fmaxf(mt, __shfl_xor(mt, 32));
-    const float mn = fmaxf(m, mt), alpha = fexp2(m - mn); m = mn;
+    if (__any(mt > m)) {
+        const float mn = fmaxf(m, mt), alpha = fexp2(m - mn); m = mn; l *= alpha;
+#pragma unroll
+        for (int i = 0; i < 16; ++i) { o0[i] *= alpha; o1[i] *= alpha; }
+    }
     float rs = 0.f;
 #pragma unroll
-    for (int i = 0; i < 16; ++i) { p0[i] = fexp2(p0[i] - mn); p1[i] = fexp2(p1[i] - mn); rs += p0[i] + p1[i]; }
-    l = l * alpha + rs;
-#pragma unroll
-    for (int i = 0; i < 16; ++i) { o0[i] *= alpha; o1[i] *= alpha; }
+    for (int i = 0; i < 16; ++i) { p0[i] = fexp2(p0[i] - m); p1[i] = fexp2(p1[i] - m); rs += p0[i] + p1[i]; }
+    l += rs;
     pf[0] = packfrag(p0, 0); pf[1] = packfrag(p0, 1); pf[2] = packfrag(p1, 0); pf[3] = packfrag(p1, 1);
 }
 DI void store_o(bf16_t* orow, const f32x16& o0, const f32x16& o1, float inv, int hh) {
@@ -417,7 +496,7 @@
         *(u32x2*)(orow + 8 * g + 4 * hh) = w0; *(u32x2*)(orow + 32 + 8 * g + 4 * hh) = w1; }
 }
 
-DI void fox_unit(LAS unsigned char* lds, const bf16_t* PA, const float* cum, bf16_t* O, int b, int h, int qb) {
+DI void fox_unit(LAS unsigned char* lds, const bf16_t* PA, const float* cum, const unsigned* kn2, bf16_t* O, int b, int h, int qb) {
     const Lane L = mklane();
     const size_t rowbase = (size_t)b * SEQ;
     const int q0 = qb * 256, q0w = q0 + L.wid * 32, myq = q0w + L.r;
@@ -428,42 +507,64 @@
     bf16x8 qf[4];
 #pragma unroll
     for (int ds = 0; ds < 4; ++ds) qf[ds] = *(const bf16x8*)(Qp + 16 * ds + 8 * L.hh);
-    const float cq2 = cumh[myq] * LOG2E, c1 = 0.125f * LOG2E;
+    const float c1 = 0.125f * LOG2E;
+    float qn2 = 0.f;
+#pragma unroll
+    for (int ds = 0; ds < 4; ++ds)
+#pragma unroll
+        for (int j = 0; j < 8; ++j) { const float qv = bf2f((unsigned short)qf[ds][j]); qn2 += qv * qv; }
+    qn2 += __shfl_xor(qn2, 32);
+    const float kmax2 = __uint_as_float(kn2[(b * 8 + h) * 2]) + __uint_as_float(kn2[(b * 8 + h) * 2 + 1]);
+    const float smax = sqrtf(qn2 * kmax2) * c1 * 1.01f + 1e-3f;
     const int NT = (q0 + 256) / 64;
     float m = -INFINITY, l = 0.f; f32x16 o0, o1;
 #pragma unroll
     for (int i = 0; i < 16; ++i) { o0[i] = 0.f; o1[i] = 0.f; }
+    bool seen = false;
+    LAS int* flags = (LAS int*)(lds + OFF_FLAG);
     u32x4 kreg, vreg; float creg = 0.f;
 #define FOX_LOAD(t) do { kreg = *(const u32x4*)(Kp + (size_t)((t) * 64 + L.srow) * LD_AB + L.sch * 8); vreg = *(const u32x4*)(Vp + (size_t)((t) * 64 + L.srow) * LD_AB + L.sch * 8); \
         if (L.tid < 64) creg = cumh[(t) * 64 + L.tid] * (-LOG2E); } while (0)
 #define FOX_WRITE(bf) do { *(LAS u32x4*)(lds + OFF_K + (bf) * KBUF + L.srow * 144 + L.sch * 16) = kreg; *(LAS u32x4*)(lds + OFF_V + (bf) * VBUF + L.srow * 144 + L.sch * 16) = vreg; \
         if (L.tid < 64) *(LAS float*)(lds + OFF_C + (bf) * 256 + L.tid * 4) = creg; } while (0)
-    FOX_LOAD(0); FOX_WRITE(0); __syncthreads();
-    for (int t = 0; t < NT; ++t) {
-        if (t + 1 < NT) FOX_LOAD(t + 1);
-        const int k0 = t * 64, bf = t & 1;
+    FOX_LOAD(NT - 1); FOX_WRITE(0); __syncthreads();
+    for (int it = 0; it < NT; ++it) {
+        const int t = NT - 1 - it, k0 = t * 64, bf = it & 1;
+        if (t > 0) FOX_LOAD(t - 1);
+        bool done = false;
         if (k0 <= q0w + 31) {
-            f32x16 p0, p1;
-            qk_tile<4, 144>(p0, p1, lds + OFF_K + bf * KBUF, qf, L);
             const LAS unsigned char* Cb = lds + OFF_C + bf * 256;
-#pragma unroll
-            for (int g = 0; g < 4; ++g) { const f32x4 ca = *(const LAS f32x4*)(Cb + (8 * g + 4 * L.hh) * 4), cb = *(const LAS f32x4*)(Cb + (32 + 8 * g + 4 * L.hh) * 4);
-#pragma unroll
-                for (int e = 0; e < 4; ++e) { p0[4 * g + e] = fmaf(p0[4 * g + e], c1, cq2 + ca[e]); p1[4 * g + e] = fmaf(p1[4 * g + e], c1, cq2 + cb[e]); } }
-            if (k0 + 63 > q0w) {
-#pragma unroll
-                for (int i = 0; i < 16; ++i) { const int key = k0 + crow(i, L.hh); if (key > myq) p0[i] = -INFINITY; if (key + 32 > myq) p1[i] = -INFINITY; } }
-            bf16x8 pf[4];
-            online_softmax(p0, p1, m, l, o0, o1, pf);
-            pv_tile(o0, o1, lds + OFF_V + bf * VBUF, pf, L);
-        }
-        if (t + 1 < NT) FOX_WRITE((t + 1) & 1);
+            const float nck_last = *(const LAS float*)(Cb + 63 * 4);
+            done = seen && __all(smax + nck_last - m < -40.0f);
+            if (!done) {
+                f32x16 p0, p1;
+                qk_tile<4, 144>(p0, p1, lds + OFF_K + bf * KBUF, qf, L);
+#pragma unroll
+                for (int g = 0; g < 4; ++g) { const f32x4 ca = *(const LAS f32x4*)(Cb + (8 * g + 4 * L.hh) * 4), cb = *(const LAS f32x4*)(Cb + (32 + 8 * g + 4 * L.hh) * 4);
+#pragma unroll
+                    for (int e = 0; e < 4; ++e) { p0[4 * g + e] = fmaf(p0[4 * g + e], c1, ca[e]); p1[4 * g + e] = fmaf(p1[4 * g + e], c1, cb[e]); } }
+                if (k0 + 63 > q0w) {
+#pragma unroll
+                    for (int i = 0; i < 16; ++i) { const int key = k0 + crow(i, L.hh); if (key > myq) p0[i] = -INFINITY; if (key + 32 > myq) p1[i] = -INFINITY; } }
+                bf16x8 pf[4];
+                online_softmax(p0, p1, m, l, o0, o1, pf);
+                pv_tile(o0, o1, lds + OFF_V + bf * VBUF, pf, L);
+                seen = true;
+            }
+        }
+        if (L.lane == 0) flags[(it & 1) * 8 + L.wid] = done ? 1 : 0;
+        if (t > 0) FOX_WRITE((it + 1) & 1);
         __syncthreads();
+        int alld = 1;
+#pragma unroll
+        for (int w = 0; w < 8; ++w) alld &= flags[(it & 1) * 8 + w];
+        if (alld) break;
     }
 #undef FOX_LOAD
 #undef FOX_WRITE
     const float lt = l + __shfl_xor(l, 32);
     store_o(O + (rowbase + myq) * DM + h * 64, o0, o1, 1.0f / lt, L.hh);
+    __syncthreads();
 }
 
 DI void chk_unit(LAS unsigned char* lds, const bf16_t* PA, const float* rel_bias, bf16_t* O, int b, int h, int g4) {
@@ -699,6 +800,22 @@
     __syncthreads();
 }
 
+
+constexpr int RSTD_OFF = 131072 + 1024;
+DI void rstd_prepass(LAS unsigned char* lds, const pg8::StaticOrder& S, const float* ssq, int tid) {
+    LAS float* tab = (LAS float*)(lds + RSTD_OFF);
+    pg8::Unit u;
+#pragma unroll 1
+    for (int i = 0; i < 4 && S.next(i, u); ++i) {
+        const int r = tid >> 1, hf = tid & 1;
+        const f32x4* sp = (const f32x4*)(ssq + (size_t)(u.pm * 256 + r) * 16 + hf * 8);
+        const f32x4 a = sp[0], b = sp[1];
+        float t = ((a[0] + a[1]) + (a[2] + a[3])) + ((b[0] + b[1]) + (b[2] + b[3]));
+        t += __shfl_xor(t, 1);
+        if (hf == 0) tab[i * 256 + r] = 1.0f / sqrtf(t * (1.0f / 1024.0f) + EPS);
+    }
+    __syncthreads();
+}
 struct Params {
     const float* x; const int* pos; const float* norm_mix; const float* norm_mlp; const float* norm_final;
     const float* w_in_ab; const float* b_forget; const float* rel_bias; const float* w_out_ab;
@@ -719,7 +836,7 @@
     bf16_t* WinAB = (bf16_t*)(ws + WS_WINAB); bf16_t* WoutAB = (bf16_t*)(ws + WS_WOUTAB); bf16_t* WinCD = (bf16_t*)(ws + WS_WINCD);
     bf16_t* Wuq = (bf16_t*)(ws + WS_WUQ); bf16_t* Wukv = (bf16_t*)(ws + WS_WUKV); bf16_t* WoutCD = (bf16_t*)(ws + WS_WOUTCD);
     bf16_t* Wup0 = (bf16_t*)(ws + WS_WUP0); bf16_t* Wup1 = (bf16_t*)(ws + WS_WUP1); bf16_t* Wdn0 = (bf16_t*)(ws + WS_WDN0); bf16_t* Wdn1 = (bf16_t*)(ws + WS_WDN1);
-    float* LOGF = (float*)(ws + WS_LOGF); float* CUM = (float*)(ws + WS_CUM); float* TAB = (float*)(ws + WS_TAB); bf16_t* KR = (bf16_t*)(ws + WS_KR);
+    float* LOGF = (float*)(ws + WS_LOGF); float* CUM = (float*)(ws + WS_CUM); float* TAB = (float*)(ws + WS_TAB); bf16_t* KR = (bf16_t*)(ws + WS_KR); float* SSQ = (float*)(ws + WS_SSQ); unsigned* KN2 = (unsigned*)(ws + WS_CTL + CTL_KN2);
     bf16_t* XN = (bf16_t*)(ws + WS_XN); bf16_t* CQN = (bf16_t*)(ws + WS_CQN); bf16_t* CKVN = (bf16_t*)(ws + WS_CKVN); bf16_t* OB = (bf16_t*)(ws + WS_O);
     bf16_t* BIG = (bf16_t*)(ws + WS_BIG); bf16_t* QF = (bf16_t*)(ws + WS_QF); bf16_t* KVF = (bf16_t*)(ws + WS_KVF);
     cg::grid_group grid = cg::this_grid();
@@ -743,18 +860,18 @@
         LAS float* scr = (LAS float*)(lds + wave * 8704);
         for (int it = gw; ; it += ngw) {
             int r = it; bool hit = false;
-#define TR(W, K, LDN, C0, NC, WT, R0) if (!hit) { const int n_it = ((K) / 64) * ((NC) / 32); if (r < n_it) { transpose_item((W), (K), (LDN), (C0), (WT), (R0), (NC) / 32, scr, r, lane); hit = true; } else r -= n_it; }
-            TR(P.w_in_ab, 1024, NSRC_AB, 0, 1536, WinAB, 0)
-            TR(P.w_in_ab, 1024, NSRC_AB, 1544, 1536, WinAB, 1536)
-            TR(P.w_out_ab, 1024, 1024, 0, 1024, WoutAB, 0)
-            TR(P.w_in_cd, 1024, NSRC_CD, 0, NSRC_CD, WinCD, 0)
-            TR(P.w_uq, 384, 768, 0, 768, Wuq, 0)
-            TR(P.w_ukv, 256, 1024, 0, 1024, Wukv, 0)
-            TR(P.w_out_cd, 1024, 1024, 0, 1024, WoutCD, 0)
-            TR(P.w_up, 1024, 4096, 0, 4096, Wup0, 0)
-            TR(P.w_up + (size_t)1024 * 4096, 1024, 4096, 0, 4096, Wup1, 0)
-            TR(P.w_down, 4096, 1024, 0, 1024, Wdn0, 0)
-            TR(P.w_down + (size_t)4096 * 1024, 4096, 1024, 0, 1024, Wdn1, 0)
+#define TR(W, K, LDN, C0, NC, WT, R0, GN) if (!hit) { const int n_it = ((K) / 64) * ((NC) / 32); if (r < n_it) { transpose_item((W), (K), (LDN), (C0), (WT), (R0), (NC) / 32, scr, r, lane, (GN)); hit = true; } else r -= n_it; }
+            TR(P.w_in_ab, 1024, NSRC_AB, 0, 1536, WinAB, 0, nullptr)
+            TR(P.w_in_ab, 1024, NSRC_AB, 1544, 1536, WinAB, 1536, nullptr)
+            TR(P.w_out_ab, 1024, 1024, 0, 1024, WoutAB, 0, nullptr)
+            TR(P.w_in_cd, 1024, NSRC_CD, 0, NSRC_CD, WinCD, 0, P.norm_mix + DM)
+            TR(P.w_uq, 384, 768, 0, 768, Wuq, 0, nullptr)
+            TR(P.w_ukv, 256, 1024, 0, 1024, Wukv, 0, nullptr)
+            TR(P.w_out_cd, 1024, 1024, 0, 1024, WoutCD, 0, nullptr)
+            TR(P.w_up, 1024, 4096, 0, 4096, Wup0, 0, P.norm_mlp)
+            TR(P.w_up + (size_t)1024 * 4096, 1024, 4096, 0, 4096, Wup1, 0, P.norm_mlp + DM)
+            TR(P.w_down, 4096, 1024, 0, 1024, Wdn0, 0, nullptr)
+            TR(P.w_down + (size_t)4096 * 1024, 4096, 1024, 0, 1024, Wdn1, 0, nullptr)
 #undef TR
             if (!hit) break;
         }
@@ -763,7 +880,7 @@
         LAS float* wfaT = (LAS float*)lds;
         for (int i = tid; i < 8192; i += NTHREADS) { const int k = i >> 3, j = i & 7; wfaT[j * 1024 + k] = P.w_in_ab[(size_t)k * NSRC_AB + 1536 + j]; }
         __syncthreads();
-        norm_rows_bf16<true>(P.x, P.norm_mix, XN, gw, ngw, lane, wfaT, P.b_forget, LOGF);
+        norm_rows_bf16<true>(P.x, P.norm_mix, XN, gw, ngw, lane, wfaT, P.b_forget, LOGF, P.pos, TAB);
         __syncthreads();
         SEAM(0);
     }
@@ -781,15 +898,15 @@
             __syncthreads();
         }
         pg8::Gemm g{XN, WinAB, MT, LD_AB, DM}; pg8::StaticOrder S; S.init(MT, LD_AB, G, bx);
-        pg8::EpiStore<0> E{BIG, LD_AB};
-        pg8::gemm_phase<pg8::EpiStore<0>, pg8::StaticOrder, true, true>(lds, g, S, E);
+        pg8::EpiStoreAB E{BIG, LD_AB, KN2};
+        pg8::gemm_phase<pg8::EpiStoreAB, pg8::StaticOrder, true, true>(lds, g, S, E);
         SEAM(1);
     }
     if (IN(2)) {
         const int bh = vcu >> 3, s = vcu & 7, b = bh >> 3, h = bh & 7;
         {
-            att::fox_unit(lds, BIG, CUM, OB, b, h, 15 - s);
-            att::fox_unit(lds, BIG, CUM, OB, b, h, s);
+            att::fox_unit(lds, BIG, CUM, KN2, OB, b, h, 15 - s);
+            att::fox_unit(lds, BIG, CUM, KN2, OB, b, h, s);
             att::chk_unit(lds, BIG, P.rel_bias, OB, b, h, 2 * s);
             att::chk_unit(lds, BIG, P.rel_bias, OB, b, h, 2 * s + 1);
         }
@@ -797,28 +914,28 @@
     }
     if (IN(3)) {
         pg8::Gemm g{OB, WoutAB, MT, DM, DM}; pg8::StaticOrder S; S.init(MT, DM, G, bx);
-        pg8::EpiResid E{P.x, P.out, DM};
-        pg8::gemm_phase<pg8::EpiResid, pg8::StaticOrder, true, true>(lds, g, S, E);
+        pg8::EpiResidN E{P.x, P.out, XN, SSQ, DM};
+        pg8::gemm_phase<pg8::EpiResidN, pg8::StaticOrder, true, true>(lds, g, S, E);
         SEAM(3);
     }
-    if (IN(4)) { norm_rows_bf16<false>(P.out, P.norm_mlp, XN, gw, ngw, lane, nullptr, nullptr, nullptr); SEAM(4); }
     if (IN(5)) {
         pg8::Gemm g{XN, Wup0, MT, DFF, DM}; pg8::StaticOrder S; S.init(MT, DFF, G, bx);
-        pg8::EpiStore<1> E{BIG, DFF};
-        pg8::gemm_phase<pg8::EpiStore<1>, pg8::StaticOrder, true, true>(lds, g, S, E);
+        rstd_prepass(lds, S, SSQ, tid);
+        pg8::EpiStore<1, 1> E{BIG, DFF, (const LAS float*)(lds + RSTD_OFF), 0};
+        pg8::gemm_phase<pg8::EpiStore<1, 1>, pg8::StaticOrder, true, true>(lds, g, S, E);
         SEAM(5);
     }
     if (IN(6)) {
         pg8::Gemm g{BIG, Wdn0, MT, DM, DFF}; pg8::StaticOrder S; S.init(MT, DM, G, bx);
-        pg8::EpiResid E{P.out, P.out, DM};
-        pg8::gemm_phase<pg8::EpiResid, pg8::StaticOrder, true, true>(lds, g, S, E);
+        pg8::EpiResidN E{P.out, P.out, XN, SSQ, DM};
+        pg8::gemm_phase<pg8::EpiResidN, pg8::StaticOrder, true, true>(lds, g, S, E);
         SEAM(6);
     }
-    if (IN(7)) { norm_rows_bf16<false>(P.out, P.norm_mix + DM, XN, gw, ngw, lane, nullptr, nullptr, nullptr); SEAM(7); }
     if (IN(8)) {
         pg8::Gemm g{XN, WinCD, MT, LD_CD, DM}; pg8::StaticOrder S; S.init(MT, LD_CD, G, bx);
-        pg8::EpiStore<0> E{BIG, LD_CD};
-        pg8::gemm_phase<pg8::EpiStore<0>, pg8::StaticOrder, true, true>(lds, g, S, E);
+        rstd_prepass(lds, S, SSQ, tid);
+        pg8::EpiStore<0, 1> E{BIG, LD_CD, (const LAS float*)(lds + RSTD_OFF), 0};
+        pg8::gemm_phase<pg8::EpiStore<0, 1>, pg8::StaticOrder, true, true>(lds, g, S, E);
         SEAM(8);
     }
     if (IN(9)) { mla_prep_rows(BIG, P.pos, P.q_norm, P.kv_norm, CQN, CKVN, TAB, KR, gw, ngw, lane); SEAM(9); }
@@ -830,7 +947,7 @@
           pg8::EpiQRope E{QF, 768, TAB};
           pg8::gemm_phase<pg8::EpiQRope, pg8::StaticOrder, true, true>(lds, g, S, E); }
         if (P10SEL & 2) { pg8::Gemm g{CKVN, Wukv, MT, 1024, 256 + P.pad}; pg8::StaticOrder S; S.init(MT, 1024, G, bx);
-          pg8::EpiStore<0> E{KVF, 1024};
+          pg8::EpiStore<0> E{KVF, 1024, nullptr, 0};
           pg8::gemm_phase<pg8::EpiStore<0>, pg8::StaticOrder, true, true>(lds, g, S, E); }
         SEAM(10);
     }
@@ -846,15 +963,15 @@
     }
     if (IN(12)) {
         pg8::Gemm g{OB, WoutCD, MT, DM, DM}; pg8::StaticOrder S; S.init(MT, DM, G, bx);
-        pg8::EpiResid E{P.out, P.out, DM};
-        pg8::gemm_phase<pg8::EpiResid, pg8::StaticOrder, true, true>(lds, g, S, E);
+        pg8::EpiResidN E{P.out, P.out, XN, SSQ, DM};
+        pg8::gemm_phase<pg8::EpiResidN, pg8::StaticOrder, true, true>(lds, g, S, E);
         SEAM(12);
     }
-    if (IN(13)) { norm_rows_bf16<false>(P.out, P.norm_mlp + DM, XN, gw, ngw, lane, nullptr, nullptr, nullptr); SEAM(13); }
     if (IN(14)) {
         pg8::Gemm g{XN, Wup1, MT, DFF, DM}; pg8::StaticOrder S; S.init(MT, DFF, G, bx);
-        pg8::EpiStore<1> E{BIG, DFF};
-        pg8::gemm_phase<pg8::EpiStore<1>, pg8::StaticOrder, true, true>(lds, g, S, E);
+        rstd_prepass(lds, S, SSQ, tid);
+        pg8::EpiStore<1, 1> E{BIG, DFF, (const LAS float*)(lds + RSTD_OFF), 0};
+        pg8::gemm_phase<pg8::EpiStore<1, 1>, pg8::StaticOrder, true, true>(lds, g, S, E);
         SEAM(14);
     }
     if (IN(15)) {
@@ -890,6 +1007,7 @@
     p.w_in_cd = (const float*)d_in[9]; p.q_norm = (const float*)d_in[10]; p.kv_norm = (const float*)d_in[11]; p.w_uq = (const float*)d_in[12]; p.w_ukv = (const float*)d_in[13]; p.w_out_cd = (const float*)d_in[14];
     p.w_up = (const float*)d_in[15]; p.w_down = (const float*)d_in[16];
     p.out = (float*)d_out; p.ws = (unsigned char*)d_ws;
+    if (hipMemsetAsync((char*)d_ws + WS_CTL, 0, CTL_BYTES, stream) != hipSuccess) { fprintf(stderr, "kernel_launch: hipMemsetAsync failed\n"); return; }
 #if MK_MULTI_LAUNCH
     for (int ph = 0; ph < N_PHASES; ++ph) {
         p.ph_lo = ph; p.ph_hi = ph + 1; p.coop = 0;
@@ -898,7 +1016,6 @@
     }
 #else
     p.ph_lo = 0; p.ph_hi = N_PHASES; p.coop = 1;
-    if (hipMemsetAsync((char*)d_ws + WS_CTL, 0, CTL_BYTES, stream) != hipSuccess) { fprintf(stderr, "kernel_launch: hipMemsetAsync failed\n"); return; }
     void* args[] = {&p};
     hipError_t e = hipLaunchCooperativeKernel((const void*)fwd_kernel, dim3(grid), dim3(NTHREADS), args, LDS_BYTES, stream);
     if (e != hipSuccess) fprintf(stderr, "cooperative launch failed: %s (grid %d)\n", hipGetErrorString(e), grid);
```

After: 1.304 ms. 3.5% less time.
